# Performance work log

Hardware: AMD Instinct MI355X
Metric: run time of the kernel (lower is better)

The kernel has to match this reference:

```python
"""One inference step of a hybrid conditioned decoder trunk (DEPTH layers + final RMSNorm), run for a prompt group and a sample group that share every weight.

Layer 2i  : macaron FFN/2 -> [GLA heads || multi-scale pooling groups] (one input proj, one output proj) -> FFN/2
Layer 2i+1: macaron FFN/2 -> [MLA heads || Conformer conv channels]    (one input proj, one output proj) -> FFN/2
Every sub-layer: RMSNorm, adaLN shift/scale from silu(c) @ W + b, gated residual (FFNs additionally weighted 1/2).

Inputs: x_prompt (BATCH,SEQ,D), x_sample (DEC_BATCH,DEC_SEQ,D),
  state_gla (N_EVEN,DEC_BATCH,GLA_HEADS,GLA_DK,GLA_DV), state_pool (N_EVEN,DEC_BATCH,POOL_HIST,POOL_WIDTH),
  cache_ckv (N_ODD,N_POOL,PAGE_SIZE,MLA_KV_RANK), cache_krope (N_ODD,N_POOL,PAGE_SIZE,MLA_ROPE),
  state_conv (N_ODD,DEC_BATCH,CONV_HIST,CONV_CH), page_table (DEC_BATCH,PAST_LEN//PAGE_SIZE) int32,
  c_prompt (BATCH,D), c_sample (DEC_BATCH,D), then weights.
Returns (y_prompt (BATCH,SEQ,D), y_sample (DEC_BATCH,DEC_SEQ,D),
  gla_prompt (N_EVEN,BATCH,4,64,128), gla_sample (N_EVEN,DEC_BATCH,4,64,128),
  pool_prompt (N_EVEN,BATCH,15,512), pool_sample (N_EVEN,DEC_BATCH,15,512),
  ckv_prompt (N_ODD,BATCH,SEQ,256), ckv_sample (N_ODD,DEC_BATCH,DEC_SEQ,256),
  krope_prompt (N_ODD,BATCH,SEQ,32), krope_sample (N_ODD,DEC_BATCH,DEC_SEQ,32),
  conv_prompt (N_ODD,BATCH,30,512), conv_sample (N_ODD,DEC_BATCH,30,512)).
ckv/krope rows are per-token rows in the layout of one slot of the paged pool.
"""
import jax, jax.numpy as jnp
from jax import lax
import numpy as np

D_MODEL = 1024
BATCH = 2
SEQ = 8192
DEPTH = 2
DEC_BATCH = 128
DEC_SEQ = 4
PAST_LEN = 8192
PAGE_SIZE = 128

N_EVEN = (DEPTH + 1) // 2
N_ODD = DEPTH // 2
N_MOD = 9
EPS = 1e-6
NEG = -1e30
GLA_HEADS = 4
GLA_DK = D_MODEL // 16
GLA_DV = D_MODEL // 8
GLA_GATE_RANK = 16
GLA_TAU = 16.0
GLA_CHUNK = 64
POOL_WINDOWS = (2, 4, 8, 16)
POOL_GROUP = D_MODEL // 8
POOL_WIDTH = len(POOL_WINDOWS) * POOL_GROUP
POOL_HIST = max(POOL_WINDOWS) - 1
MLA_HEADS = 8
MLA_Q_RANK = 3 * D_MODEL // 8
MLA_KV_RANK = D_MODEL // 4
MLA_NOPE = D_MODEL // 16
MLA_ROPE = D_MODEL // 32
MLA_V = D_MODEL // 16
MLA_SCALE = (MLA_NOPE + MLA_ROPE) ** -0.5
ROPE_BASE = 10000.0
Q_BLOCK = 128
CONV_WIDTH = 31
CONV_CH = D_MODEL // 2
CONV_HIST = CONV_WIDTH - 1
D_FF = 2816
EV_IN_SIZES = (GLA_HEADS * GLA_DK, GLA_HEADS * GLA_DK, GLA_HEADS * GLA_DV, GLA_HEADS * GLA_DV, GLA_GATE_RANK, POOL_WIDTH)
EV_IN = sum(EV_IN_SIZES)
EV_OUT = GLA_HEADS * GLA_DV + POOL_WIDTH
OD_IN_SIZES = (MLA_Q_RANK, MLA_KV_RANK, MLA_ROPE, 2 * CONV_CH)
OD_IN = sum(OD_IN_SIZES)
OD_OUT = MLA_HEADS * MLA_V + CONV_CH


def split_cols(z, sizes):
    idx = np.cumsum(sizes)[:-1].tolist()
    return jnp.split(z, idx, axis=-1)


def rmsnorm(x, g):
    xf = x.astype(jnp.float32)
    y = xf * lax.rsqrt(jnp.mean(xf * xf, axis=-1, keepdims=True) + EPS)
    return (y * g.astype(jnp.float32)).astype(x.dtype)


def layernorm(x, g, b):
    xf = x.astype(jnp.float32)
    mu = jnp.mean(xf, axis=-1, keepdims=True)
    var = jnp.mean(jnp.square(xf - mu), axis=-1, keepdims=True)
    y = (xf - mu) * lax.rsqrt(var + EPS)
    return (y * g.astype(jnp.float32) + b.astype(jnp.float32)).astype(x.dtype)


def rope(x, pos):
    half = x.shape[-1] // 2
    freqs = ROPE_BASE ** (-jnp.arange(half, dtype=jnp.float32) / half)
    ang = pos.astype(jnp.float32)[:, None] * freqs[None, :]
    shape = (pos.shape[0],) + (1,) * (x.ndim - 3) + (half,)
    cos = jnp.cos(ang).reshape(shape)
    sin = jnp.sin(ang).reshape(shape)
    xf = x.astype(jnp.float32)
    x1, x2 = xf[..., :half], xf[..., half:]
    return jnp.concatenate([x1 * cos - x2 * sin, x2 * cos + x1 * sin], axis=-1).astype(x.dtype)


def modulate(x, g, shift, scale):
    return rmsnorm(x, g) * (1.0 + scale[:, None, :]) + shift[:, None, :]


def swiglu(h, w1, w3, w2):
    return (jax.nn.silu(h @ w1) * (h @ w3)) @ w2


def gla_recurrence(q, k, v, log_a, s0):
    '''Gated linear attention S_t = diag(a_t) S_{t-1} + k_t^T v_t, o_t = q_t S_t, in chunk form (exact per token).
    q, k, log_a: (B,T,H,DK); v: (B,T,H,DV); s0: (B,H,DK,DV).'''
    B, T, H, _ = q.shape
    DV = v.shape[-1]
    C = GLA_CHUNK if T % GLA_CHUNK == 0 else T
    n = T // C

    def chunks(t):
        return t.astype(jnp.float32).reshape(B, n, C, H, t.shape[-1]).transpose(1, 0, 3, 2, 4)

    causal = jnp.tril(jnp.ones((C, C), dtype=bool))

    def step(S, inp):
        qc, kc, vc, ac = inp
        b = jnp.cumsum(ac, axis=2)
        b_last = b[:, :, -1:, :]
        qi = qc * jnp.exp(b)
        ki = kc * jnp.exp(-b)
        att = jnp.where(causal, jnp.einsum('bhtk,bhsk->bhts', qi, ki), 0.0)
        o = jnp.einsum('bhtk,bhkv->bhtv', qi, S) + jnp.einsum('bhts,bhsv->bhtv', att, vc)
        S = jnp.exp(b_last)[:, :, 0, :, None] * S + jnp.einsum('bhsk,bhsv->bhkv', kc * jnp.exp(b_last - b), vc)
        return S, o

    S, o = lax.scan(step, s0.astype(jnp.float32), (chunks(q), chunks(k), chunks(v), chunks(log_a)))
    o = o.transpose(1, 0, 3, 2, 4).reshape(B, T, H, DV)
    return o.astype(v.dtype), S.astype(s0.dtype)


def pool_mix(u, hist, p0, pool_w, pool_scale):
    '''Causal multi-scale pooling: group g takes the trailing mean over POOL_WINDOWS[g] positions (cumsum form), minus the token.
    u: (B,T,POOL_WIDTH); hist: (B,POOL_HIST,POOL_WIDTH) previous rows (zeros before position 0).'''
    B, T, _ = u.shape
    L = POOL_HIST
    full = jnp.concatenate([hist, u], axis=1)
    cs = jnp.cumsum(full.astype(jnp.float32), axis=1)
    cs = jnp.concatenate([jnp.zeros((B, 1, POOL_WIDTH), jnp.float32), cs], axis=1)
    t = jnp.arange(T)
    means = []
    for g, w in enumerate(POOL_WINDOWS):
        sl = slice(g * POOL_GROUP, (g + 1) * POOL_GROUP)
        win = cs[:, L + 1:, sl] - cs[:, L + 1 - w:L + 1 - w + T, sl]
        cnt = jnp.minimum(p0 + t + 1, w).astype(jnp.float32)
        means.append(win / cnt[None, :, None])
    pooled = jnp.concatenate(means, axis=-1).astype(u.dtype) - u
    mixed = jnp.einsum('btgc,gcd->btgd', pooled.reshape(B, T, len(POOL_WINDOWS), POOL_GROUP), pool_w)
    return mixed.reshape(B, T, POOL_WIDTH) * pool_scale, full[:, -L:]


def even_mixer(h, s0, hist, p0, w_in, gate_w2, gate_b, out_norm, pool_w, pool_scale, w_out):
    B, T, _ = h.shape
    q, k, v, r, g_low, u = split_cols(h @ w_in, EV_IN_SIZES)
    log_a = jax.nn.log_sigmoid((g_low @ gate_w2 + gate_b).astype(jnp.float32)) / GLA_TAU
    hd = lambda t, d: t.reshape(B, T, GLA_HEADS, d)
    o, S = gla_recurrence(hd(q, GLA_DK) * (GLA_DK ** -0.5), hd(k, GLA_DK), hd(v, GLA_DV), hd(log_a, GLA_DK), s0)
    o = rmsnorm(o, out_norm.reshape(GLA_HEADS, GLA_DV)).reshape(B, T, GLA_HEADS * GLA_DV) * jax.nn.silu(r)
    pooled, hist_new = pool_mix(u, hist, p0, pool_w, pool_scale)
    y = jnp.concatenate([o, pooled], axis=-1) @ w_out
    return y, S, hist_new


def mla_scores(q_lat, q_rope, ckv, kr):
    s = jnp.einsum('bqhr,bkr->bhqk', q_lat, ckv, preferred_element_type=jnp.float32)
    s = s + jnp.einsum('bqhd,bkd->bhqk', q_rope, kr, preferred_element_type=jnp.float32)
    return s * MLA_SCALE


def mla_prompt(q_lat, q_rope, ckv, kr):
    B, T, H, R = q_lat.shape
    blk = Q_BLOCK if T % Q_BLOCK == 0 else T
    nb = T // blk
    kpos = jnp.arange(T)

    def one(args):
        ql, qr, qpos = args
        s = mla_scores(ql, qr, ckv, kr)
        s = jnp.where(kpos[None, :] <= qpos[:, None], s, NEG)
        p = jax.nn.softmax(s, axis=-1).astype(ckv.dtype)
        return jnp.einsum('bhqk,bkr->bqhr', p, ckv)

    to_blocks = lambda t: t.reshape((B, nb, blk) + t.shape[2:]).swapaxes(0, 1)
    out = lax.map(one, (to_blocks(q_lat), to_blocks(q_rope), kpos.reshape(nb, blk)))
    return out.swapaxes(0, 1).reshape(B, T, H, R)


def mla_sample(q_lat, q_rope, ckv, kr, past_ckv, past_kr):
    T = q_lat.shape[1]
    P = past_ckv.shape[1]
    s_past = mla_scores(q_lat, q_rope, past_ckv, past_kr)
    s_new = mla_scores(q_lat, q_rope, ckv, kr)
    s_new = jnp.where(jnp.tril(jnp.ones((T, T), dtype=bool)), s_new, NEG)
    p = jax.nn.softmax(jnp.concatenate([s_past, s_new], axis=-1), axis=-1).astype(ckv.dtype)
    return (jnp.einsum('bhqk,bkr->bqhr', p[..., :P], past_ckv)
            + jnp.einsum('bhqk,bkr->bqhr', p[..., P:], ckv))


def odd_mixer(h, conv_hist, p0, past, w_in, q_norm, w_uq, kv_norm, w_uk, w_uv,
              conv_w, conv_b, conv_norm_g, conv_norm_b, w_out):
    B, T, _ = h.shape
    cq, ckv_raw, kr_raw, glu = split_cols(h @ w_in, OD_IN_SIZES)
    pos = p0 + jnp.arange(T)
    q = (rmsnorm(cq, q_norm) @ w_uq).reshape(B, T, MLA_HEADS, MLA_NOPE + MLA_ROPE)
    q_nope, q_rope = q[..., :MLA_NOPE], rope(q[..., MLA_NOPE:], pos)
    q_lat = jnp.einsum('bthd,rhd->bthr', q_nope, w_uk)
    ckv = rmsnorm(ckv_raw, kv_norm)
    kr = rope(kr_raw, pos)
    if past is None:
        lat = mla_prompt(q_lat, q_rope, ckv, kr)
    else:
        lat = mla_sample(q_lat, q_rope, ckv, kr, past[0], past[1])
    attn = jnp.einsum('bthr,rhv->bthv', lat, w_uv).reshape(B, T, MLA_HEADS * MLA_V)
    a, gt = jnp.split(glu, 2, axis=-1)
    u = a * jax.nn.sigmoid(gt)
    full = jnp.concatenate([conv_hist, u], axis=1)
    cv = lax.conv_general_dilated(full, conv_w[:, None, :], window_strides=(1,), padding='VALID',
                                  dimension_numbers=('NWC', 'WIO', 'NWC'), feature_group_count=CONV_CH)
    cv = jax.nn.silu(layernorm(cv + conv_b, conv_norm_g, conv_norm_b))
    y = jnp.concatenate([attn, cv], axis=-1) @ w_out
    return y, ckv, kr, full[:, -CONV_HIST:]


def forward(x, c, p0, gla_init, pool_init, conv_init, mla_past, p):
    B = x.shape[0]
    new_gla, new_pool, new_ckv, new_kr, new_conv = [], [], [], [], []
    for layer in range(DEPTH):
        mod = (jax.nn.silu(c) @ p['ada_w'][layer] + p['ada_b'][layer]).reshape(B, N_MOD, D_MODEL)
        h = modulate(x, p['norm_g'][layer, 0], mod[:, 0], mod[:, 1])
        x = x + 0.5 * mod[:, 2][:, None, :] * swiglu(h, p['ffn_w1'][layer, 0], p['ffn_w3'][layer, 0], p['ffn_w2'][layer, 0])
        h = modulate(x, p['norm_g'][layer, 1], mod[:, 3], mod[:, 4])
        i = layer // 2
        if layer % 2 == 0:
            y, S, hist = even_mixer(h, gla_init[i], pool_init[i], p0, p['ev_w_in'][i], p['ev_gate_w2'][i], p['ev_gate_b'][i],
                                    p['ev_out_norm'][i], p['ev_pool_w'][i], p['ev_pool_scale'][i], p['ev_w_out'][i])
            new_gla.append(S)
            new_pool.append(hist)
        else:
            past = None if mla_past is None else mla_past[i]
            y, ckv, kr, chist = odd_mixer(h, conv_init[i], p0, past, p['od_w_in'][i], p['od_q_norm'][i], p['od_w_uq'][i],
                                          p['od_kv_norm'][i], p['od_w_uk'][i], p['od_w_uv'][i], p['od_conv_w'][i],
                                          p['od_conv_b'][i], p['od_conv_norm_g'][i], p['od_conv_norm_b'][i], p['od_w_out'][i])
            new_ckv.append(ckv)
            new_kr.append(kr)
            new_conv.append(chist)
        x = x + mod[:, 5][:, None, :] * y
        h = modulate(x, p['norm_g'][layer, 2], mod[:, 6], mod[:, 7])
        x = x + 0.5 * mod[:, 8][:, None, :] * swiglu(h, p['ffn_w1'][layer, 1], p['ffn_w3'][layer, 1], p['ffn_w2'][layer, 1])
    y = rmsnorm(x, p['final_norm'])
    return (y, jnp.stack(new_gla), jnp.stack(new_pool), jnp.stack(new_ckv), jnp.stack(new_kr), jnp.stack(new_conv))


def setup_inputs(seed: int = 0) -> dict:
    key = jax.random.key(seed)
    ks = iter(jax.random.split(key, 64))
    nrm = lambda shape, s: jax.random.normal(next(ks), shape, jnp.float32) * s
    D = D_MODEL
    n_pages = PAST_LEN // PAGE_SIZE
    n_used = DEC_BATCH * n_pages
    n_pool = (5 * n_used + 3) // 4
    x_prompt = nrm((BATCH, SEQ, D), 1.0)
    x_sample = nrm((DEC_BATCH, DEC_SEQ, D), 1.0)
    state_gla = nrm((N_EVEN, DEC_BATCH, GLA_HEADS, GLA_DK, GLA_DV), 0.5)
    state_pool = nrm((N_EVEN, DEC_BATCH, POOL_HIST, POOL_WIDTH), 1.0)
    cache_ckv = nrm((N_ODD, n_pool, PAGE_SIZE, MLA_KV_RANK), 1.0)
    cache_krope = nrm((N_ODD, n_pool, PAGE_SIZE, MLA_ROPE), 1.0)
    state_conv = nrm((N_ODD, DEC_BATCH, CONV_HIST, CONV_CH), 0.5)
    page_table = jax.random.permutation(next(ks), n_pool)[:n_used].astype(jnp.int32).reshape(DEC_BATCH, n_pages)
    c_prompt = nrm((BATCH, D), 1.0)
    c_sample = nrm((DEC_BATCH, D), 1.0)
    return {
        'x_prompt': x_prompt, 'x_sample': x_sample,
        'state_gla': state_gla, 'state_pool': state_pool,
        'cache_ckv': cache_ckv, 'cache_krope': cache_krope, 'state_conv': state_conv,
        'page_table': page_table, 'c_prompt': c_prompt, 'c_sample': c_sample,
        'ada_w': nrm((DEPTH, D, N_MOD * D), D ** -0.5),
        'ada_b': nrm((DEPTH, N_MOD * D), 0.02),
        'norm_g': 1.0 + nrm((DEPTH, 3, D), 0.02),
        'ffn_w1': nrm((DEPTH, 2, D, D_FF), D ** -0.5),
        'ffn_w3': nrm((DEPTH, 2, D, D_FF), D ** -0.5),
        'ffn_w2': nrm((DEPTH, 2, D_FF, D), D_FF ** -0.5),
        'ev_w_in': nrm((N_EVEN, D, EV_IN), D ** -0.5),
        'ev_gate_w2': nrm((N_EVEN, GLA_GATE_RANK, GLA_HEADS * GLA_DK), GLA_GATE_RANK ** -0.5),
        'ev_gate_b': nrm((N_EVEN, GLA_HEADS * GLA_DK), 0.02),
        'ev_out_norm': 1.0 + nrm((N_EVEN, GLA_HEADS * GLA_DV), 0.02),
        'ev_pool_w': nrm((N_EVEN, len(POOL_WINDOWS), POOL_GROUP, POOL_GROUP), POOL_GROUP ** -0.5),
        'ev_pool_scale': 1.0 + nrm((N_EVEN, POOL_WIDTH), 0.1),
        'ev_w_out': nrm((N_EVEN, EV_OUT, D), EV_OUT ** -0.5),
        'od_w_in': nrm((N_ODD, D, OD_IN), D ** -0.5),
        'od_q_norm': 1.0 + nrm((N_ODD, MLA_Q_RANK), 0.02),
        'od_w_uq': nrm((N_ODD, MLA_Q_RANK, MLA_HEADS * (MLA_NOPE + MLA_ROPE)), MLA_Q_RANK ** -0.5),
        'od_kv_norm': 1.0 + nrm((N_ODD, MLA_KV_RANK), 0.02),
        'od_w_uk': nrm((N_ODD, MLA_KV_RANK, MLA_HEADS, MLA_NOPE), MLA_KV_RANK ** -0.5),
        'od_w_uv': nrm((N_ODD, MLA_KV_RANK, MLA_HEADS, MLA_V), MLA_KV_RANK ** -0.5),
        'od_conv_w': nrm((N_ODD, CONV_WIDTH, CONV_CH), CONV_WIDTH ** -0.5),
        'od_conv_b': nrm((N_ODD, CONV_CH), 0.02),
        'od_conv_norm_g': 1.0 + nrm((N_ODD, CONV_CH), 0.02),
        'od_conv_norm_b': nrm((N_ODD, CONV_CH), 0.02),
        'od_w_out': nrm((N_ODD, OD_OUT, D), OD_OUT ** -0.5),
        'final_norm': 1.0 + nrm((D,), 0.02),
    }


def reference(x_prompt, x_sample, state_gla, state_pool, cache_ckv, cache_krope, state_conv, page_table,
              c_prompt, c_sample, ada_w, ada_b, norm_g, ffn_w1, ffn_w3, ffn_w2,
              ev_w_in, ev_gate_w2, ev_gate_b, ev_out_norm, ev_pool_w, ev_pool_scale, ev_w_out,
              od_w_in, od_q_norm, od_w_uq, od_kv_norm, od_w_uk, od_w_uv, od_conv_w, od_conv_b,
              od_conv_norm_g, od_conv_norm_b, od_w_out, final_norm):
    p = dict(ada_w=ada_w, ada_b=ada_b, norm_g=norm_g, ffn_w1=ffn_w1, ffn_w3=ffn_w3, ffn_w2=ffn_w2,
             ev_w_in=ev_w_in, ev_gate_w2=ev_gate_w2, ev_gate_b=ev_gate_b, ev_out_norm=ev_out_norm,
             ev_pool_w=ev_pool_w, ev_pool_scale=ev_pool_scale, ev_w_out=ev_w_out,
             od_w_in=od_w_in, od_q_norm=od_q_norm, od_w_uq=od_w_uq, od_kv_norm=od_kv_norm,
             od_w_uk=od_w_uk, od_w_uv=od_w_uv, od_conv_w=od_conv_w, od_conv_b=od_conv_b,
             od_conv_norm_g=od_conv_norm_g, od_conv_norm_b=od_conv_norm_b, od_w_out=od_w_out,
             final_norm=final_norm)
    B = x_prompt.shape[0]
    DB = x_sample.shape[0]
    dt = x_prompt.dtype
    gla0 = jnp.zeros((N_EVEN, B, GLA_HEADS, GLA_DK, GLA_DV), state_gla.dtype)
    pool0 = jnp.zeros((N_EVEN, B, POOL_HIST, POOL_WIDTH), dt)
    conv0 = jnp.zeros((N_ODD, B, CONV_HIST, CONV_CH), dt)
    y_prompt, gla_p, pool_p, ckv_p, kr_p, conv_p = forward(x_prompt, c_prompt, 0, gla0, pool0, conv0, None, p)
    past_len = page_table.shape[1] * cache_ckv.shape[2]
    mla_past = [(cache_ckv[i, page_table].reshape(DB, past_len, MLA_KV_RANK),
                 cache_krope[i, page_table].reshape(DB, past_len, MLA_ROPE)) for i in range(N_ODD)]
    y_sample, gla_s, pool_s, ckv_s, kr_s, conv_s = forward(x_sample, c_sample, past_len, state_gla, state_pool,
                                                           state_conv, mla_past, p)
    return (y_prompt, y_sample, gla_p, gla_s, pool_p, pool_s, ckv_p, ckv_s, kr_p, kr_s, conv_p, conv_s)
```

## Files before the change

kernel.hip:

```cpp
#include <hip/hip_runtime.h>
#include <cstdio>
#include <cstdint>
#define GAS __attribute__((address_space(1)))
#define LAS __attribute__((address_space(3)))
constexpr int DM = 1024, MP = 16384, MS = 512, MT = MP + MS, TP = 8192, NBAT = 130, FF = 2816;
constexpr int MODLD = 18432;
constexpr int ZE = 2304, ZO = 1792;
constexpr float QSCALE = 0.10206207261596577f * 1.4426950408889634f;
__device__ __forceinline__ int bidx(int row) { return row < MP ? (row >> 13) : 2 + ((row - MP) >> 2); }
__device__ __forceinline__ int posof(int row) { return row < MP ? (row & (TP - 1)) : TP + ((row - MP) & 3); }
__device__ __forceinline__ float bf2f(unsigned short b) { return __uint_as_float(((unsigned)b) << 16); }
__device__ __forceinline__ unsigned f2bf(float f) { unsigned u = __builtin_bit_cast(unsigned, f); return (u + 0x7fffu + ((u >> 16) & 1u)) >> 16; }
__device__ __forceinline__ unsigned pk2(float lo, float hi) { return f2bf(lo) | (f2bf(hi) << 16); }
__device__ __forceinline__ float sigmoidf_(float x) { return __builtin_amdgcn_rcpf(1.0f + __expf(-x)); }
__device__ __forceinline__ float siluf_(float x) { return x * __builtin_amdgcn_rcpf(1.0f + __expf(-x)); }
namespace pg8 {
#define PG8_LAS __attribute__((address_space(3)))
typedef unsigned short bf16_t;
typedef short bf16x8 __attribute__((ext_vector_type(8)));
typedef float f32x4 __attribute__((ext_vector_type(4)));
typedef unsigned u32x4 __attribute__((ext_vector_type(4)));
constexpr int BM = 256, BK = 64, HALF = 128, HTB = HALF * BK * 2  , STAGE_BYTES = 8 * HTB, NXCD = 8, WGM = 8;

__host__ __device__ __forceinline__ int lds_byte(int r, int c) { const int st = (r >> 4) * 2 + (c >> 5), rr = r & 15, cc = c & 31, ob = rr * 64 + cc * 2; return st * 1024 + (ob ^ (((ob >> 9) & 1) << 5)); }
__host__ __device__ __forceinline__ void stage_rc(int b, int& R, int& C) { const int st = b / 1024, sb = b % 1024, swz = sb ^ (((sb >> 9) & 1) << 5); R = (st >> 1) * 16 + swz / 64; C = (st & 1) * 32 + (swz % 64) / 2; }
__host__ __device__ __forceinline__ int perm32(int rho) { const int n = rho >> 4, i = rho & 15; return 8 * (i >> 2) + 4 * n + (i & 3); }

struct Unit { int pm, pn, koff; };
struct Gemm { const bf16_t* A; const bf16_t* Bt; int M, N, K, lda, ldb; };

struct StaticOrder {
    int nM, nN, nwg, G, c;
    __host__ __device__ void init(int M, int N, int G_, int c_) { nM = M / BM; nN = N / BM; nwg = nM * nN; G = G_; c = c_; }
    __host__ __device__ bool next(int i, Unit& u) const {
        const long L = (long)i * G + c; if (L >= nwg) return false;
        int wgid = (int)L; { const int q = nwg / NXCD, r = nwg % NXCD, xcd = wgid % NXCD, off = wgid / NXCD; wgid = (xcd < r ? xcd * (q + 1) : r * (q + 1) + (xcd - r) * q) + off; }
        const int nig = WGM * nN, gid = wgid / nig, fm = gid * WGM, gsz = (nM - fm) < WGM ? (nM - fm) : WGM;
        u.pm = fm + ((wgid % nig) % gsz); u.pn = (wgid % nig) / gsz; u.koff = 0; return true;
    }
    __device__ __forceinline__ void a_ready(const Unit&) const {}
    __device__ __forceinline__ void done(const Unit&) const {}
};
struct SplitKOrder {
    int pm0, nP, nN, nch, kc, G, c;
    __device__ bool next(int i, Unit& u) const { const int j = i * G + c; if (j >= nP * nN * nch) return false; const int ch = j % nch, t = j / nch; u.pn = t % nN; u.pm = pm0 + t / nN; u.koff = ch * kc; return true; }
    __device__ __forceinline__ void a_ready(const Unit&) const {}
    __device__ __forceinline__ void done(const Unit&) const {}
};

__device__ __forceinline__ unsigned cvt_pk_bf16(float lo, float hi) { unsigned r; asm volatile("v_cvt_pk_bf16_f32 %0, %1, %2" : "=v"(r) : "v"(lo), "v"(hi)); return r; }

struct EpiPlain {
    static constexpr bool PERM = true, AFTER_DRAIN = false;
    bf16_t* O; int ldc;
    __device__ __forceinline__ void operator()(const f32x4 (&acc)[2][2][4][2], const Unit& u, int wr, int wc, int fr, int fq) const {
        const int row0 = u.pm * BM + wr * 64 + fr, col0 = u.pn * BM + wc * 32 + 8 * fq;
#pragma unroll
        for (int ai = 0; ai < 2; ++ai)
#pragma unroll
            for (int m = 0; m < 4; ++m) { bf16_t* rowp = O + (size_t)(row0 + ai * HALF + m * 16) * ldc + col0;
#pragma unroll
                for (int bj = 0; bj < 2; ++bj) { const f32x4 v0 = acc[ai][bj][m][0], v1 = acc[ai][bj][m][1];
                    u32x4 w; w.x = cvt_pk_bf16(v0[0], v0[1]); w.y = cvt_pk_bf16(v0[2], v0[3]); w.z = cvt_pk_bf16(v1[0], v1[1]); w.w = cvt_pk_bf16(v1[2], v1[3]);
                    *(u32x4*)(rowp + bj * HALF) = w; } }
    }
};
struct EpiSwiglu {
    static constexpr bool PERM = true, AFTER_DRAIN = false;
    bf16_t* O; int ldc;
    __device__ __forceinline__ void operator()(const f32x4 (&acc)[2][2][4][2], const Unit& u, int wr, int wc, int fr, int fq) const {
        const int row0 = u.pm * BM + wr * 64 + fr, col0 = u.pn * HALF + wc * 32 + 8 * fq;
#pragma unroll
        for (int ai = 0; ai < 2; ++ai)
#pragma unroll
            for (int m = 0; m < 4; ++m) { bf16_t* rowp = O + (size_t)(row0 + ai * HALF + m * 16) * ldc + col0;
                float o[8];
#pragma unroll
                for (int n = 0; n < 2; ++n)
#pragma unroll
                    for (int e = 0; e < 4; ++e) { const float g = acc[ai][0][m][n][e], uu = acc[ai][1][m][n][e]; o[n * 4 + e] = siluf_(g) * uu; }
                u32x4 w; w.x = cvt_pk_bf16(o[0], o[1]); w.y = cvt_pk_bf16(o[2], o[3]); w.z = cvt_pk_bf16(o[4], o[5]); w.w = cvt_pk_bf16(o[6], o[7]);
                *(u32x4*)rowp = w; }
    }
};
struct EpiRes {
    static constexpr bool PERM = false, AFTER_DRAIN = false;
    const float* bp; const float* bs; float* out; const float* gate; float coef;
    __device__ __forceinline__ void operator()(const f32x4 (&acc)[2][2][4][2], const Unit& u, int wr, int wc, int fr, int fq) const {
#pragma unroll
        for (int ai = 0; ai < 2; ++ai)
#pragma unroll
            for (int m = 0; m < 4; ++m) { const int row = u.pm * BM + ai * HALF + wr * 64 + m * 16 + fr; const int b = bidx(row);
                const float* base = (row < MP ? bp : bs) + (size_t)row * DM; const float* gr = gate + (size_t)b * MODLD; float* orow = out + (size_t)row * DM;
#pragma unroll
                for (int bj = 0; bj < 2; ++bj)
#pragma unroll
                    for (int n = 0; n < 2; ++n) { const int col = u.pn * BM + bj * HALF + wc * 32 + n * 16 + 4 * fq;
                        const f32x4 xin = *(const f32x4*)(base + col), g = *(const f32x4*)(gr + col);
                        *(f32x4*)(orow + col) = xin + (g * coef) * acc[ai][bj][m][n]; } }
    }
};
struct EpiPartial {
    static constexpr bool PERM = false, AFTER_DRAIN = false;
    float* slab;
    __device__ __forceinline__ void operator()(const f32x4 (&acc)[2][2][4][2], const Unit& u, int wr, int wc, int fr, int fq) const {
        float* sb = slab + (size_t)(u.koff >> 8) * (MS * DM);
#pragma unroll
        for (int ai = 0; ai < 2; ++ai)
#pragma unroll
            for (int m = 0; m < 4; ++m) { const int row = u.pm * BM + ai * HALF + wr * 64 + m * 16 + fr - MP; float* orow = sb + (size_t)row * DM;
#pragma unroll
                for (int bj = 0; bj < 2; ++bj)
#pragma unroll
                    for (int n = 0; n < 2; ++n) { const int col = u.pn * BM + bj * HALF + wc * 32 + n * 16 + 4 * fq; *(f32x4*)(orow + col) = acc[ai][bj][m][n]; } }
    }
};
struct EpiMod {
    static constexpr bool PERM = false, AFTER_DRAIN = false;
    float* out; const float* bias;
    __device__ __forceinline__ void operator()(const f32x4 (&acc)[2][2][4][2], const Unit& u, int wr, int wc, int fr, int fq) const {
#pragma unroll
        for (int ai = 0; ai < 2; ++ai)
#pragma unroll
            for (int m = 0; m < 4; ++m) { const int row = u.pm * BM + ai * HALF + wr * 64 + m * 16 + fr; float* orow = out + (size_t)row * MODLD;
#pragma unroll
                for (int bj = 0; bj < 2; ++bj)
#pragma unroll
                    for (int n = 0; n < 2; ++n) { const int col = u.pn * BM + bj * HALF + wc * 32 + n * 16 + 4 * fq;
                        *(f32x4*)(orow + col) = acc[ai][bj][m][n] + *(const f32x4*)(bias + col); } }
    }
};
struct EpiQ {
    static constexpr bool PERM = false, AFTER_DRAIN = false;
    bf16_t* O; const float* rt;
    __device__ __forceinline__ void operator()(const f32x4 (&acc)[2][2][4][2], const Unit& u, int wr, int wc, int fr, int fq) const {
        typedef unsigned u32x2 __attribute__((ext_vector_type(2)));
#pragma unroll
        for (int ai = 0; ai < 2; ++ai)
#pragma unroll
            for (int m = 0; m < 4; ++m) { const int row = u.pm * BM + ai * HALF + wr * 64 + m * 16 + fr; const int pos = posof(row);
                const float* rtp = rt + (size_t)pos * 32 + 8 * fq;
#pragma unroll
                for (int bj = 0; bj < 2; ++bj) { const int gc0 = u.pn * BM + bj * HALF + wc * 32; const bool isrope = (gc0 % 96) == 64;
                    f32x4 v0 = acc[ai][bj][m][0] * QSCALE, v1 = acc[ai][bj][m][1] * QSCALE;
                    if (isrope) { const f32x4 cs0 = *(const f32x4*)(rtp), cs1 = *(const f32x4*)(rtp + 4);
                        const float c[4] = {cs0[0], cs0[2], cs1[0], cs1[2]}, s[4] = {cs0[1], cs0[3], cs1[1], cs1[3]};
                        f32x4 a, b;
#pragma unroll
                        for (int e = 0; e < 4; ++e) { a[e] = v0[e] * c[e] - v1[e] * s[e]; b[e] = v1[e] * c[e] + v0[e] * s[e]; }
                        v0 = a; v1 = b; }
                    bf16_t* p = O + (size_t)row * 768 + gc0 + 4 * fq;
                    u32x2 w0; w0.x = cvt_pk_bf16(v0[0], v0[1]); w0.y = cvt_pk_bf16(v0[2], v0[3]); *(u32x2*)p = w0;
                    u32x2 w1; w1.x = cvt_pk_bf16(v1[0], v1[1]); w1.y = cvt_pk_bf16(v1[2], v1[3]); *(u32x2*)(p + 16) = w1; }
                asm volatile("" ::: "memory"); }
    }
};

template <class Epi, class Sched, bool ALIGN_EPI = false, bool SP2 = false>
__device__ __forceinline__ void gemm_phase(PG8_LAS unsigned char* lds, const Gemm g, const Sched& S, const Epi& E) {
    int tid = threadIdx.x; asm volatile("" : "+v"(tid));
    const int wid = __builtin_amdgcn_readfirstlane(tid >> 6), lane = tid & 63, wr = wid >> 2, wc = wid & 3, fr = lane & 15, fq = lane >> 4;
    const int K = g.K, nt = K / BK;
    unsigned voffA[2], voffB[2];
#pragma unroll
    for (int i = 0; i < 2; ++i) { int R, C; stage_rc(tid * 16 + i * 8192, R, C); const int Rb = Epi::PERM ? ((R & ~31) + perm32(R & 31)) : R;
        voffA[i] = (unsigned)(R * g.lda + C) * 2u; voffB[i] = (unsigned)(Rb * g.ldb + C) * 2u; }
    const size_t kstep = (size_t)(BK * 2);
    const int lda = g.lda, ldb = g.ldb;
    const size_t hstepA = (size_t)HALF * lda * 2, hstepB = (size_t)HALF * ldb * 2;
    const size_t tstepA = 2 * hstepA, tstepB = 2 * hstepB;
    const unsigned ldsw = (unsigned)wid * 1024u;
    const int aoff = lds_byte(wr * 64 + fr, fq * 8), boff = lds_byte(wc * 32 + fr, fq * 8);
#define PG8_SA(b, h) (((b) * 2 + (h)) * HTB)
#define PG8_SB(b, h) ((4 + (b) * 2 + (h)) * HTB)
#define PG8_STAGE(bufoff, gbase, voff) do { _Pragma("unroll") for (int _i = 0; _i < 2; ++_i) \
        __builtin_amdgcn_global_load_lds((const unsigned*)((const char*)(gbase) + (voff)[_i]), (PG8_LAS unsigned*)(lds + (bufoff) + ldsw + _i * 8192), 16, 0, 0); } while (0)
#define PG8_LDA(dst, b, h) do { _Pragma("unroll") for (int m = 0; m < 4; ++m) _Pragma("unroll") for (int k = 0; k < 2; ++k) dst[m][k] = *(const PG8_LAS bf16x8*)(lds + PG8_SA(b, h) + aoff + m * 2048 + k * 1024); } while (0)
#define PG8_LDB(dst, b, h) do { _Pragma("unroll") for (int n = 0; n < 2; ++n) _Pragma("unroll") for (int k = 0; k < 2; ++k) dst[n][k] = *(const PG8_LAS bf16x8*)(lds + PG8_SB(b, h) + boff + n * 2048 + k * 1024); } while (0)
#define PG8_MMA(ai, bj, At, Bt) do { __builtin_amdgcn_s_setprio(1); _Pragma("unroll") for (int m = 0; m < 4; ++m) _Pragma("unroll") for (int n = 0; n < 2; ++n) _Pragma("unroll") for (int k = 0; k < 2; ++k) \
        acc[ai][bj][m][n] = __builtin_amdgcn_mfma_f32_16x16x32_bf16(Bt[n][k], At[m][k], acc[ai][bj][m][n], 0, 0, 0); __builtin_amdgcn_s_setprio(0); } while (0)
#define PG8_WAIT_V(n) asm volatile("s_waitcnt vmcnt(" #n ")" ::: "memory")
#define PG8_WAIT_L(n) asm volatile("s_waitcnt lgkmcnt(" #n ")" ::: "memory")
#define PG8_BAR __builtin_amdgcn_s_barrier()
#define PG8_SCHED __builtin_amdgcn_sched_barrier(0)
    Unit cur, nxt; int ui = 0;
    if (!S.next(0, cur)) return;
    f32x4 acc[2][2][4][2];
#pragma unroll
    for (int a = 0; a < 2; ++a)
#pragma unroll
        for (int b = 0; b < 2; ++b)
#pragma unroll
            for (int m = 0; m < 4; ++m)
#pragma unroll
                for (int n = 0; n < 2; ++n) acc[a][b][m][n] = (f32x4){0.f, 0.f, 0.f, 0.f};
    bf16x8 At[4][2], B0[2][2], B1[2][2];
    const char* cA = (const char*)g.A + (size_t)cur.pm * tstepA + (size_t)cur.koff * 2; const char* cB = (const char*)g.Bt + (size_t)cur.pn * tstepB + (size_t)cur.koff * 2;
    S.a_ready(cur);
    if constexpr (SP2) {
        PG8_STAGE(PG8_SB(0, 0), cB, voffB); PG8_STAGE(PG8_SB(0, 1), cB + hstepB, voffB); PG8_STAGE(PG8_SA(0, 0), cA, voffA); PG8_STAGE(PG8_SA(0, 1), cA + hstepA, voffA);
        if (wr == 1) PG8_BAR;
        PG8_WAIT_V(2); PG8_BAR;
        PG8_STAGE(PG8_SB(1, 0), cB + kstep, voffB); PG8_STAGE(PG8_SA(1, 0), cA + kstep, voffA); PG8_STAGE(PG8_SB(1, 1), cB + hstepB + kstep, voffB);
        PG8_WAIT_V(6); PG8_BAR;
    } else {
        PG8_STAGE(PG8_SB(0, 0), cB, voffB); PG8_STAGE(PG8_SA(0, 0), cA, voffA); PG8_STAGE(PG8_SB(0, 1), cB + hstepB, voffB); PG8_STAGE(PG8_SA(0, 1), cA + hstepA, voffA);
        if (wr == 1) PG8_BAR;
        PG8_WAIT_V(4); PG8_BAR;
        PG8_STAGE(PG8_SB(1, 0), cB + kstep, voffB); PG8_STAGE(PG8_SA(1, 0), cA + kstep, voffA); PG8_STAGE(PG8_SB(1, 1), cB + hstepB + kstep, voffB);
        PG8_WAIT_V(6); PG8_BAR;
    }
    for (;;) {
        const bool has_next = S.next(ui + 1, nxt);
        const char* nA = has_next ? (const char*)g.A + (size_t)nxt.pm * tstepA + (size_t)nxt.koff * 2 : cA; const char* nB = has_next ? (const char*)g.Bt + (size_t)nxt.pn * tstepB + (size_t)nxt.koff * 2 : cB;
        for (int t = 0; t < nt; t += 2) {
            const bool last = (t == nt - 2);
            const char* a1 = cA + (size_t)(t + 1) * kstep;
            const char* a2 = last ? nA : cA + (size_t)(t + 2) * kstep; const char* b2 = last ? nB : cB + (size_t)(t + 2) * kstep;
            const char* a3 = a2 + kstep; const char* b3 = b2 + kstep;
            if (last && has_next) S.a_ready(nxt);
            if constexpr (SP2) {
            PG8_LDB(B0, 0, 0); PG8_LDB(B1, 0, 1); PG8_SCHED; PG8_LDA(At, 0, 0); PG8_STAGE(PG8_SA(1, 1), a1 + hstepA, voffA);
            PG8_WAIT_V(8); PG8_WAIT_L(0); PG8_BAR; PG8_MMA(0, 0, At, B0); PG8_MMA(0, 1, At, B1); PG8_BAR; PG8_SCHED;
            PG8_LDA(At, 0, 1); PG8_STAGE(PG8_SB(0, 0), b2, voffB); PG8_STAGE(PG8_SB(0, 1), b2 + hstepB, voffB); PG8_STAGE(PG8_SA(0, 0), a2, voffA);
            PG8_WAIT_V(8); PG8_WAIT_L(0); PG8_BAR; PG8_MMA(1, 0, At, B0); PG8_MMA(1, 1, At, B1); PG8_BAR; PG8_SCHED;
            PG8_LDB(B0, 1, 0); PG8_LDB(B1, 1, 1); PG8_SCHED; PG8_LDA(At, 1, 0); PG8_STAGE(PG8_SA(0, 1), a2 + hstepA, voffA);
            PG8_WAIT_V(8); PG8_WAIT_L(0); PG8_BAR; PG8_MMA(0, 0, At, B0); PG8_MMA(0, 1, At, B1); PG8_BAR; PG8_SCHED;
            PG8_LDA(At, 1, 1); PG8_STAGE(PG8_SB(1, 0), b3, voffB); PG8_STAGE(PG8_SB(1, 1), b3 + hstepB, voffB); PG8_STAGE(PG8_SA(1, 0), a3, voffA);
            PG8_WAIT_V(8); PG8_WAIT_L(0); PG8_BAR; PG8_MMA(1, 0, At, B0); PG8_MMA(1, 1, At, B1); PG8_BAR; PG8_SCHED;
            } else {
            PG8_LDB(B0, 0, 0); PG8_SCHED; PG8_LDA(At, 0, 0); PG8_STAGE(PG8_SA(1, 1), a1 + hstepA, voffA);
            PG8_WAIT_L(8); PG8_BAR; PG8_WAIT_L(0); PG8_MMA(0, 0, At, B0); PG8_BAR; PG8_SCHED;
            PG8_LDB(B1, 0, 1); PG8_STAGE(PG8_SB(0, 0), b2, voffB);
            PG8_BAR; PG8_WAIT_L(0); PG8_MMA(0, 1, At, B1); PG8_BAR;
            PG8_LDA(At, 0, 1); PG8_STAGE(PG8_SA(0, 0), a2, voffA);
            PG8_BAR; PG8_WAIT_L(0); PG8_MMA(1, 0, At, B0); PG8_BAR; PG8_SCHED;
            PG8_STAGE(PG8_SB(0, 1), b2 + hstepB, voffB);
            PG8_WAIT_V(6); PG8_BAR; PG8_MMA(1, 1, At, B1); PG8_BAR;
            PG8_LDB(B0, 1, 0); PG8_SCHED; PG8_LDA(At, 1, 0); PG8_STAGE(PG8_SA(0, 1), a2 + hstepA, voffA);
            PG8_WAIT_L(8); PG8_BAR; PG8_WAIT_L(0); PG8_MMA(0, 0, At, B0); PG8_BAR; PG8_SCHED;
            PG8_LDB(B1, 1, 1); PG8_STAGE(PG8_SB(1, 0), b3, voffB);
            PG8_BAR; PG8_WAIT_L(0); PG8_MMA(0, 1, At, B1); PG8_BAR;
            PG8_LDA(At, 1, 1); PG8_STAGE(PG8_SA(1, 0), a3, voffA);
            PG8_BAR; PG8_WAIT_L(0); PG8_MMA(1, 0, At, B0); PG8_BAR; PG8_SCHED;
            PG8_STAGE(PG8_SB(1, 1), b3 + hstepB, voffB);
            PG8_WAIT_V(6); PG8_BAR; PG8_MMA(1, 1, At, B1); PG8_BAR;
            }
        }
        if constexpr (ALIGN_EPI) { if (wr == 0) PG8_BAR; }
        if constexpr (!Epi::AFTER_DRAIN) { E(acc, cur, wr, wc, fr, fq); S.done(cur); }
        if (!has_next) break;
#pragma unroll
        for (int a = 0; a < 2; ++a)
#pragma unroll
            for (int b = 0; b < 2; ++b)
#pragma unroll
                for (int m = 0; m < 4; ++m)
#pragma unroll
                    for (int n = 0; n < 2; ++n) acc[a][b][m][n] = (f32x4){0.f, 0.f, 0.f, 0.f};
        cur = nxt; cA = nA; cB = nB; ++ui;
        if constexpr (ALIGN_EPI) { if (wr == 1) PG8_BAR; }
    }
    PG8_WAIT_V(0);
    if constexpr (!ALIGN_EPI) { if (wr == 0) PG8_BAR; }
    PG8_BAR;
    if constexpr (Epi::AFTER_DRAIN) { E.fused(acc, cur, wr, wc, fr, fq, lds, wid, lane); S.done(cur); }
#undef PG8_SA
#undef PG8_SB
#undef PG8_STAGE
#undef PG8_LDA
#undef PG8_LDB
#undef PG8_MMA
#undef PG8_WAIT_V
#undef PG8_WAIT_L
#undef PG8_BAR
#undef PG8_SCHED
}
}
constexpr size_t MiB = 1u << 20;
constexpr size_t WS_CTL = 0, CTL_ZERO_BYTES = 1 * MiB;
constexpr size_t WS_W13T = 2 * MiB, W13T_STRIDE = 11 * MiB;
constexpr size_t WS_W2T = 46 * MiB, W2T_STRIDE = 5767168;
constexpr size_t WS_EVIN = 68 * MiB, WS_EVOUT = 73 * MiB, WS_ODIN = 75 * MiB, WS_ODOUT = 79 * MiB, WS_WUQ = 81 * MiB, WS_WKV = 82 * MiB;
constexpr size_t WS_ADAT = 83 * MiB, WS_SC = 119 * MiB, WS_RT = 120 * MiB, WS_MOD = 122 * MiB;
constexpr size_t WS_X = 140 * MiB, WS_H = 206 * MiB, WS_ACT = 239 * MiB, WS_Z = 330 * MiB, WS_OP = 405 * MiB;
constexpr size_t WS_US = 438 * MiB, WS_DS = 470 * MiB, WS_CQN = 471 * MiB, WS_CKVB = 484 * MiB, WS_KRB = 493 * MiB, WS_Q = 495 * MiB, WS_KV = 520 * MiB;
constexpr size_t WS_PART = 552 * MiB, WS_QD = 586 * MiB, WS_SLAB = 592 * MiB, WS_DUMMY = 616 * MiB, WS_END = 682 * MiB;
constexpr int NSPLIT = 8, PART_F = 32 * 256 + 64;
constexpr size_t O_Y = 0, O_GLAP = 17301504, O_GLAS = O_GLAP + 65536, O_POOLP = O_GLAS + 4194304, O_POOLS = O_POOLP + 15360, O_CKV = O_POOLS + 983040,
                 O_KR = O_CKV + 4325376, O_CONVP = O_KR + 540672, O_CONVS = O_CONVP + 30720, O_END = O_CONVS + 1966080;
constexpr int CW_TMO = 0, CW_CODE = 1, CW_BAR = 4096;
constexpr int RING_BYTES = 131072, LDSCTL_OFF = RING_BYTES, MISC_OFF = LDSCTL_OFF + 320, LDS_BYTES = 147456;
constexpr int NWAVES = 8;

typedef unsigned short bf16;
typedef unsigned v4u __attribute__((ext_vector_type(4)));
typedef unsigned v2u __attribute__((ext_vector_type(2)));
typedef float f32x4 __attribute__((ext_vector_type(4)));
typedef float f32x2 __attribute__((ext_vector_type(2)));
typedef float f32x16 __attribute__((ext_vector_type(16)));
typedef short bf16x8 __attribute__((ext_vector_type(8)));
typedef short s16x4 __attribute__((ext_vector_type(4)));
typedef GAS unsigned gu32;
#define RLX_AGENT __ATOMIC_RELAXED, __HIP_MEMORY_SCOPE_AGENT
#define LDS_WAIT() asm volatile("s_waitcnt lgkmcnt(0)" ::: "memory")
#define VM_WAIT() asm volatile("s_waitcnt vmcnt(0)" ::: "memory")


#ifndef PROBE_DUP
#define PROBE_DUP 0u
#endif
__device__ __forceinline__ int opaque_int(int v) { asm volatile("" : "+s"(v)); return v; }
#define NREP(n) ((((PROBE_DUP) >> (n)) & 1u) ? opaque_int(2) : 1)

#define XB_TMO      128
#define XB_XCNT(j)  (256  + 64 * (j))
#define XB_XSUB(j)  (1280 + 64 * (j))
#define XB_XGEN(j)  (2304 + 64 * (j))
#define XB_TOP      3328
#define XB_TOPGEN   3392
#define XCD_BAR_WORDS 3456
#define XB_SPIN_CAP (1u << 18)

__device__ __forceinline__ unsigned xb_ld(unsigned* p)              { return __hip_atomic_load(p, __ATOMIC_RELAXED, __HIP_MEMORY_SCOPE_AGENT); }
__device__ __forceinline__ unsigned xb_add(unsigned* p, unsigned v) { return __hip_atomic_fetch_add(p, v, __ATOMIC_RELAXED, __HIP_MEMORY_SCOPE_AGENT); }
__device__ __forceinline__ unsigned xb_xcc_id() { return (unsigned)__builtin_amdgcn_s_getreg((3 << 11) | 20) & 0xFu; }
#define XB_SPIN(cond, bar) do { unsigned _sp = 0; while (cond) { __builtin_amdgcn_s_sleep(1); \
    if ((++_sp & 255u) == 0u) { if (xb_ld(&(bar)[XB_TMO])) break; if (_sp > XB_SPIN_CAP) { atomicAdd(&(bar)[XB_TMO], 1u); break; } } } } while (0)

struct XcdBarrier {
    unsigned* bar; unsigned x;
    volatile LAS unsigned* st;
};

__device__ __forceinline__ XcdBarrier xcd_barrier_post(unsigned* bar, volatile LAS unsigned* st) {
    XcdBarrier b; b.bar = bar; b.x = xb_xcc_id(); b.st = st;
    if (threadIdx.x == 0) (void)xb_add(&bar[XB_XCNT(b.x)], 1u);
    return b;
}
__device__ __forceinline__ void xcd_barrier_complete(unsigned* bar, unsigned x, unsigned& nloc, unsigned& nx) {
    const unsigned G = gridDim.x * gridDim.y * gridDim.z;
    unsigned sum, cnt, mine, sp = 0u;
    for (;;) {
        sum = 0u; cnt = 0u; mine = 0u;
#pragma unroll
        for (unsigned j = 0; j < 16; ++j) { const unsigned c = xb_ld(&bar[XB_XCNT(j)]); sum += c; cnt += (c > 0u) ? 1u : 0u; mine = (j == x) ? c : mine; }
        if (sum == G) break;
        __builtin_amdgcn_s_sleep(1);
        if ((++sp & 255u) == 0u) { if (xb_ld(&bar[XB_TMO])) break; if (sp > XB_SPIN_CAP) { atomicAdd(&bar[XB_TMO], 1u); break; } }
    }
    nloc = mine > 0u ? mine : 1u; nx = cnt > 0u ? cnt : 1u;
}

__device__ __forceinline__ void xcd_barrier(const XcdBarrier& b) {
    asm volatile("s_waitcnt vmcnt(0)" ::: "memory");
    __syncthreads();
    if (threadIdx.x == 0) {
        unsigned* bar = b.bar;
        __builtin_amdgcn_s_waitcnt(0);
        unsigned nloc = b.st[0], nx = b.st[1];
        if (nloc == 0u) { xcd_barrier_complete(bar, b.x, nloc, nx); b.st[0] = nloc; b.st[1] = nx; }
        const unsigned old = xb_add(&bar[XB_XSUB(b.x)], 1u);
        const unsigned gen = old / nloc;
        if (old + 1u == (gen + 1u) * nloc) {
            __builtin_amdgcn_fence(__ATOMIC_RELEASE, "agent");
            asm volatile("s_waitcnt vmcnt(0)" ::: "memory");
            const unsigned og = xb_add(&bar[XB_TOP], 1u);
            const unsigned tg = og / nx;
            if (og + 1u == (tg + 1u) * nx) xb_add(&bar[XB_TOPGEN], 1u);
            else XB_SPIN(xb_ld(&bar[XB_TOPGEN]) == tg, bar);
            __builtin_amdgcn_fence(__ATOMIC_ACQUIRE, "agent");
            xb_add(&bar[XB_XGEN(b.x)], 1u);
            asm volatile("s_waitcnt vmcnt(0)" ::: "memory");
        } else {
            XB_SPIN(xb_ld(&bar[XB_XGEN(b.x)]) == gen, bar);
            __builtin_amdgcn_fence(__ATOMIC_ACQUIRE, "agent");
            asm volatile("s_waitcnt vmcnt(0)" ::: "memory");
        }
    }
    __syncthreads();
}
struct Args { const void* in[35]; float* out; unsigned char* ws; int ph_lo, ph_hi, use_bar, k_q, k_kv, pad; };
struct Frame {
    LAS unsigned char* lds;
    volatile LAS unsigned* MISC;
    gu32* ctl;
    int tid, lane, wave, G, bx;
    unsigned char* ws; float* out;
};
__device__ __forceinline__ float wave_sum(float v) {
#pragma unroll
    for (int o = 1; o < 64; o <<= 1) v += __shfl_xor(v, o);
    return v;
}
__device__ __forceinline__ float half_sum(float v) {
#pragma unroll
    for (int o = 1; o < 32; o <<= 1) v += __shfl_xor(v, o);
    return v;
}
#define WS_PTR(T, off) ((T*)(F.ws + (off)))

enum { RM_ID = 0, RM_W1 = 1, RM_W3 = 2, RM_EVIN = 3 };
__device__ __forceinline__ int map_row(int mode, int n) {
    if (mode == RM_W1) return 256 * (n >> 7) + (n & 127);
    if (mode == RM_W3) return 256 * (n >> 7) + 128 + (n & 127);
    if (mode == RM_EVIN) return n < 1536 ? n : (n < 1552 ? 2048 + (n - 1536) : 1536 + (n - 1552));
    return n;
}
__device__ __forceinline__ void p0_transpose_item(const float* W, int N, bf16* WT, int ldk, int mode, LAS float* scr, int item, int lane) {
    const int nblk = (N + 31) / 32, kb = item / nblk, nb = item % nblk, k0 = 64 * kb, n0 = 32 * nb;
    const bool okc = (n0 + (lane & 31)) < N;
    float tv[32];
#pragma unroll
    for (int i = 0; i < 32; ++i) { const int kk = 2 * i + (lane >> 5); tv[i] = okc ? __builtin_nontemporal_load(W + (size_t)(k0 + kk) * N + n0 + (lane & 31)) : 0.f; }
#pragma unroll
    for (int i = 0; i < 32; ++i) { const int kk = 2 * i + (lane >> 5); scr[kk * 33 + (lane & 31)] = tv[i]; }
    LDS_WAIT(); asm volatile("" ::: "memory");
    const int c = lane & 7;
#pragma unroll
    for (int j = 0; j < 4; ++j) { const int n = (lane >> 3) + 8 * j; const LAS float* s = scr + (8 * c) * 33 + n;
        v4u o; o.x = pk2(s[0 * 33], s[1 * 33]); o.y = pk2(s[2 * 33], s[3 * 33]); o.z = pk2(s[4 * 33], s[5 * 33]); o.w = pk2(s[6 * 33], s[7 * 33]);
        if (n0 + n < N) *(GAS v4u*)(WT + (size_t)map_row(mode, n0 + n) * ldk + k0 + 8 * c) = o; }
    LDS_WAIT(); asm volatile("" ::: "memory");
}
__device__ __forceinline__ void p0_prologue(Frame& F, const Args& A) {
    LAS float* scr = (LAS float*)(F.lds + F.wave * 16384);
    const int gw = F.bx * NWAVES + F.wave, NGW = F.G * NWAVES;
    const float* ffn_w1 = (const float*)A.in[13]; const float* ffn_w3 = (const float*)A.in[14]; const float* ffn_w2 = (const float*)A.in[15];
    const float* ev_w_in = (const float*)A.in[16]; const float* ev_w_out = (const float*)A.in[22]; const float* od_w_in = (const float*)A.in[23]; const float* od_w_out = (const float*)A.in[33];
    const float* w_uq = (const float*)A.in[25]; const float* w_uk = (const float*)A.in[27]; const float* w_uv = (const float*)A.in[28]; const float* ada_w = (const float*)A.in[10];
    constexpr int I_W1 = 16 * 88, I_W2 = 44 * 32, I_FFN = 2 * I_W1 + I_W2;
    constexpr int I_EVIN = 16 * 65, I_EVOUT = 8 * 32, I_ODIN = 16 * 53, I_ODOUT = 16 * 32, I_UQ = 6 * 24, I_UK = 4 * 16, I_ADA = 16 * 288;
    constexpr int NITEMS = 4 * I_FFN + I_EVIN + I_EVOUT + I_ODIN + I_ODOUT + I_UQ + 2 * I_UK + 2 * I_ADA;
    for (int it = gw; it < NITEMS; it += NGW) {
        int r = it;
        if (r < 4 * I_FFN) { const int i = r / I_FFN; r -= i * I_FFN;
            bf16* w13 = WS_PTR(bf16, WS_W13T + (size_t)i * W13T_STRIDE); bf16* w2 = WS_PTR(bf16, WS_W2T + (size_t)i * W2T_STRIDE);
            if (r < I_W1) { p0_transpose_item(ffn_w1 + (size_t)i * DM * FF, FF, w13, DM, RM_W1, scr, r, F.lane); continue; } r -= I_W1;
            if (r < I_W1) { p0_transpose_item(ffn_w3 + (size_t)i * DM * FF, FF, w13, DM, RM_W3, scr, r, F.lane); continue; } r -= I_W1;
            p0_transpose_item(ffn_w2 + (size_t)i * FF * DM, DM, w2, FF, RM_ID, scr, r, F.lane); continue; }
        r -= 4 * I_FFN;
        if (r < I_EVIN) { p0_transpose_item(ev_w_in, 2064, WS_PTR(bf16, WS_EVIN), DM, RM_EVIN, scr, r, F.lane); continue; } r -= I_EVIN;
        if (r < I_EVOUT) { p0_transpose_item(ev_w_out, DM, WS_PTR(bf16, WS_EVOUT), DM, RM_ID, scr, r, F.lane); continue; } r -= I_EVOUT;
        if (r < I_ODIN) { p0_transpose_item(od_w_in, 1696, WS_PTR(bf16, WS_ODIN), DM, RM_ID, scr, r, F.lane); continue; } r -= I_ODIN;
        if (r < I_ODOUT) { p0_transpose_item(od_w_out, DM, WS_PTR(bf16, WS_ODOUT), DM, RM_ID, scr, r, F.lane); continue; } r -= I_ODOUT;
        if (r < I_UQ) { p0_transpose_item(w_uq, 768, WS_PTR(bf16, WS_WUQ), 384, RM_ID, scr, r, F.lane); continue; } r -= I_UQ;
        if (r < I_UK) { p0_transpose_item(w_uk, 512, WS_PTR(bf16, WS_WKV), 256, RM_ID, scr, r, F.lane); continue; } r -= I_UK;
        if (r < I_UK) { p0_transpose_item(w_uv, 512, WS_PTR(bf16, WS_WKV) + 512 * 256, 256, RM_ID, scr, r, F.lane); continue; } r -= I_UK;
        { const int l = r / I_ADA; r -= l * I_ADA; p0_transpose_item(ada_w + (size_t)l * DM * 9216, 9216, WS_PTR(bf16, WS_ADAT) + (size_t)l * 9216 * DM, DM, RM_ID, scr, r, F.lane); }
    }
    { constexpr int NZ = (240 + 96) * (DM / 8);
      for (int i = F.bx * 512 + F.tid; i < NZ; i += F.G * 512) { const int rr = i / (DM / 8), c8 = i % (DM / 8);
          bf16* dst = rr < 240 ? WS_PTR(bf16, WS_EVIN) + (size_t)(2064 + rr) * DM : WS_PTR(bf16, WS_ODIN) + (size_t)(1696 + rr - 240) * DM;
          *(GAS v4u*)(dst + c8 * 8) = (v4u){0u, 0u, 0u, 0u}; } }
    { const float* pool_w = (const float*)A.in[20]; const float* pool_scale = (const float*)A.in[21]; bf16* evo = WS_PTR(bf16, WS_EVOUT);
      for (int it = gw; it < 512; it += NGW) { const int g = it >> 7, c = it & 127;
          f32x4 acc[4] = {{0.f, 0.f, 0.f, 0.f}, {0.f, 0.f, 0.f, 0.f}, {0.f, 0.f, 0.f, 0.f}, {0.f, 0.f, 0.f, 0.f}};
          for (int d = 0; d < 128; ++d) { const float a = pool_w[(size_t)(g * 128 + c) * 128 + d] * pool_scale[g * 128 + d];
              const float* wr = ev_w_out + (size_t)(512 + g * 128 + d) * DM + 4 * F.lane;
#pragma unroll
              for (int j = 0; j < 4; ++j) acc[j] += a * *(const f32x4*)(wr + 256 * j); }
#pragma unroll
          for (int j = 0; j < 4; ++j)
#pragma unroll
              for (int e = 0; e < 4; ++e) evo[(size_t)(256 * j + 4 * F.lane + e) * DM + 512 + g * 128 + c] = (bf16)f2bf(acc[j][e]); } }
    { const float* cp = (const float*)A.in[8]; const float* cs = (const float*)A.in[9]; bf16* sc = WS_PTR(bf16, WS_SC);
      for (int r = gw; r < 256; r += NGW) { const float* src = r < 2 ? cp + (size_t)r * DM : cs + (size_t)(r - 2) * DM;
#pragma unroll
          for (int j = 0; j < 4; ++j) { f32x4 v = {0.f, 0.f, 0.f, 0.f}; if (r < NBAT) v = *(const f32x4*)(src + 4 * F.lane + 256 * j);
              v2u o; o.x = r < NBAT ? pk2(siluf_(v[0]), siluf_(v[1])) : 0u; o.y = r < NBAT ? pk2(siluf_(v[2]), siluf_(v[3])) : 0u;
              *(GAS v2u*)(sc + (size_t)r * DM + 4 * F.lane + 256 * j) = o; } } }
    { const f32x4* xs = (const f32x4*)A.in[1]; f32x4* xd = (f32x4*)(WS_PTR(float, WS_X) + (size_t)MP * DM);
      for (int i = F.bx * 512 + F.tid; i < MS * DM / 4; i += F.G * 512) xd[i] = xs[i]; }
    { float* rt = WS_PTR(float, WS_RT);
      for (int i = F.bx * 512 + F.tid; i < 8196 * 16; i += F.G * 512) { const int pos = i >> 4, k = i & 15;
          const float freq = exp2f(-(float)k * 0.8304820237218406f);    const float ang = (float)pos * freq; float s, c; sincosf(ang, &s, &c);
          *(f32x2*)(rt + 2 * (size_t)i) = (f32x2){c, s}; } }
}

__device__ __forceinline__ void nm_phase(Frame& F, const float* bp, const float* bs, const float* g, const float* modsh, bf16* H, float* X, const float* slab, int nch, const float* pgate, float pcoef) {
    const int gw = F.bx * NWAVES + F.wave, NGW = F.G * NWAVES;
    f32x4 gv[4];
#pragma unroll
    for (int j = 0; j < 4; ++j) gv[j] = *(const f32x4*)(g + 4 * F.lane + 256 * j);
    for (int row = gw; row < MP; row += 2 * NGW) {
        const int row2 = row + NGW; const bool has2 = row2 < MP; const int r2 = has2 ? row2 : row;
        const float* xa = bp + (size_t)row * DM + 4 * F.lane; const float* xb = bp + (size_t)r2 * DM + 4 * F.lane;
        const float* ma = modsh + (size_t)(row >> 13) * MODLD + 4 * F.lane; const float* mb = modsh + (size_t)(r2 >> 13) * MODLD + 4 * F.lane;
        f32x4 va[4], vb[4], sha[4], sca[4], shb[4], scb[4]; float sa = 0.f, sb = 0.f;
#pragma unroll
        for (int j = 0; j < 4; ++j) { va[j] = *(const f32x4*)(xa + 256 * j); vb[j] = *(const f32x4*)(xb + 256 * j); }
#pragma unroll
        for (int j = 0; j < 4; ++j) { sha[j] = *(const f32x4*)(ma + 256 * j); sca[j] = *(const f32x4*)(ma + DM + 256 * j); shb[j] = *(const f32x4*)(mb + 256 * j); scb[j] = *(const f32x4*)(mb + DM + 256 * j); }
#pragma unroll
        for (int j = 0; j < 4; ++j) { sa += (va[j][0] * va[j][0] + va[j][1] * va[j][1]) + (va[j][2] * va[j][2] + va[j][3] * va[j][3]); sb += (vb[j][0] * vb[j][0] + vb[j][1] * vb[j][1]) + (vb[j][2] * vb[j][2] + vb[j][3] * vb[j][3]); }
#pragma unroll
        for (int o = 1; o < 64; o <<= 1) { sa += __shfl_xor(sa, o); sb += __shfl_xor(sb, o); }
        const float ra = 1.0f / sqrtf(sa * (1.0f / DM) + 1e-6f), rb2 = 1.0f / sqrtf(sb * (1.0f / DM) + 1e-6f);
#pragma unroll
        for (int j = 0; j < 4; ++j) { const f32x4 h = (va[j] * ra) * gv[j] * (sca[j] + 1.0f) + sha[j]; v2u o; o.x = pk2(h[0], h[1]); o.y = pk2(h[2], h[3]);
            *(GAS v2u*)(H + (size_t)row * DM + 4 * F.lane + 256 * j) = o; }
        if (has2) {
#pragma unroll
            for (int j = 0; j < 4; ++j) { const f32x4 h = (vb[j] * rb2) * gv[j] * (scb[j] + 1.0f) + shb[j]; v2u o; o.x = pk2(h[0], h[1]); o.y = pk2(h[2], h[3]);
                *(GAS v2u*)(H + (size_t)row2 * DM + 4 * F.lane + 256 * j) = o; } }
    }
    for (int row = MP + gw; row < MT; row += NGW) {
        const float* xr = bs + (size_t)row * DM + 4 * F.lane;
        f32x4 v[4]; float ss = 0.f;
#pragma unroll
        for (int j = 0; j < 4; ++j) v[j] = *(const f32x4*)(xr + 256 * j);
        if (nch > 0) { f32x4 a[4] = {{0.f, 0.f, 0.f, 0.f}, {0.f, 0.f, 0.f, 0.f}, {0.f, 0.f, 0.f, 0.f}, {0.f, 0.f, 0.f, 0.f}};
            for (int k = 0; k < nch; ++k) { const float* sp = slab + ((size_t)k * MS + (row - MP)) * DM + 4 * F.lane;
#pragma unroll
                for (int j = 0; j < 4; ++j) a[j] += *(const f32x4*)(sp + 256 * j); }
            const float* gp = pgate + (size_t)bidx(row) * MODLD + 4 * F.lane;
#pragma unroll
            for (int j = 0; j < 4; ++j) { v[j] += (*(const f32x4*)(gp + 256 * j) * pcoef) * a[j]; *(f32x4*)(X + (size_t)row * DM + 4 * F.lane + 256 * j) = v[j]; } }
#pragma unroll
        for (int j = 0; j < 4; ++j) ss += (v[j][0] * v[j][0] + v[j][1] * v[j][1]) + (v[j][2] * v[j][2] + v[j][3] * v[j][3]);
        const float rstd = 1.0f / sqrtf(wave_sum(ss) * (1.0f / DM) + 1e-6f);
        const float* mrow = modsh + (size_t)bidx(row) * MODLD + 4 * F.lane;
#pragma unroll
        for (int j = 0; j < 4; ++j) { const f32x4 sh = *(const f32x4*)(mrow + 256 * j), sc = *(const f32x4*)(mrow + DM + 256 * j);
            const f32x4 h = (v[j] * rstd) * gv[j] * (sc + 1.0f) + sh;
            v2u o; o.x = pk2(h[0], h[1]); o.y = pk2(h[2], h[3]);
            *(GAS v2u*)(H + (size_t)row * DM + 4 * F.lane + 256 * j) = o; }
    }
}
__device__ __forceinline__ void final_phase(Frame& F, const float* X, const float* g, float* out, const float* slab, int nch, const float* pgate, float pcoef) {
    const int gw = F.bx * NWAVES + F.wave, NGW = F.G * NWAVES;
    f32x4 gv[4];
#pragma unroll
    for (int j = 0; j < 4; ++j) gv[j] = *(const f32x4*)(g + 4 * F.lane + 256 * j);
    for (int row = gw; row < MT; row += NGW) {
        const float* xr = X + (size_t)row * DM + 4 * F.lane;
        f32x4 v[4]; float ss = 0.f;
#pragma unroll
        for (int j = 0; j < 4; ++j) v[j] = *(const f32x4*)(xr + 256 * j);
        if (row >= MP) { f32x4 a[4] = {{0.f, 0.f, 0.f, 0.f}, {0.f, 0.f, 0.f, 0.f}, {0.f, 0.f, 0.f, 0.f}, {0.f, 0.f, 0.f, 0.f}};
            for (int k = 0; k < nch; ++k) { const float* sp = slab + ((size_t)k * MS + (row - MP)) * DM + 4 * F.lane;
#pragma unroll
                for (int j = 0; j < 4; ++j) a[j] += *(const f32x4*)(sp + 256 * j); }
            const float* gp = pgate + (size_t)bidx(row) * MODLD + 4 * F.lane;
#pragma unroll
            for (int j = 0; j < 4; ++j) v[j] += (*(const f32x4*)(gp + 256 * j) * pcoef) * a[j]; }
#pragma unroll
        for (int j = 0; j < 4; ++j) ss += (v[j][0] * v[j][0] + v[j][1] * v[j][1]) + (v[j][2] * v[j][2] + v[j][3] * v[j][3]);
        const float rstd = 1.0f / sqrtf(wave_sum(ss) * (1.0f / DM) + 1e-6f);
#pragma unroll
        for (int j = 0; j < 4; ++j) *(f32x4*)(out + (size_t)row * DM + 4 * F.lane + 256 * j) = (v[j] * rstd) * gv[j];
    }
}
__device__ __forceinline__ float logsig16(float x) { return (fminf(x, 0.f) - __logf(1.0f + __expf(-fabsf(x)))) * (1.0f / 16.0f); }
__device__ __forceinline__ void gla_cumdecay(Frame& F, const bf16* Z, int row0, int h, const float* gate_w2, const float* gate_b, LAS float* bcs, LAS float* gl, LAS float* seg) {
    const int tid = F.tid;
    { const int t = tid >> 3, j2 = (tid & 7) * 2; const unsigned w = *(const unsigned*)(Z + (size_t)(row0 + t) * ZE + 2048 + j2);
      gl[t * 16 + j2] = bf2f((unsigned short)(w & 0xffffu)); gl[t * 16 + j2 + 1] = bf2f((unsigned short)(w >> 16)); }
    __syncthreads();
    { const int t = tid >> 3, dk8 = (tid & 7) * 8; float x[8];
      { const f32x4 b0 = *(const f32x4*)(gate_b + h * 64 + dk8), b1 = *(const f32x4*)(gate_b + h * 64 + dk8 + 4);
#pragma unroll
        for (int e = 0; e < 4; ++e) { x[e] = b0[e]; x[4 + e] = b1[e]; } }
#pragma unroll
      for (int j = 0; j < 16; ++j) { const float gv = gl[t * 16 + j]; const f32x4 w0 = *(const f32x4*)(gate_w2 + j * 256 + h * 64 + dk8), w1 = *(const f32x4*)(gate_w2 + j * 256 + h * 64 + dk8 + 4);
#pragma unroll
          for (int e = 0; e < 4; ++e) { x[e] += gv * w0[e]; x[4 + e] += gv * w1[e]; } }
#pragma unroll
      for (int e = 0; e < 8; ++e) bcs[t * 64 + dk8 + e] = logsig16(x[e]); }
    __syncthreads();
    { const int dk = tid & 63, sg = tid >> 6; float run = 0.f;
#pragma unroll
      for (int i = 0; i < 8; ++i) { run += bcs[(sg * 8 + i) * 64 + dk]; bcs[(sg * 8 + i) * 64 + dk] = run; }
      seg[sg * 64 + dk] = run; }
    __syncthreads();
    { const int dk = tid & 63, sg = tid >> 6; float pre = 0.f;
      for (int s = 0; s < sg; ++s) pre += seg[s * 64 + dk];
#pragma unroll
      for (int i = 0; i < 8; ++i) bcs[(sg * 8 + i) * 64 + dk] += pre; }
    __syncthreads();
}
__device__ __forceinline__ void gla_g1_unit(Frame& F, const Args& A, int unit) {
    const bf16* Z = WS_PTR(bf16, WS_Z); float* US = WS_PTR(float, WS_US); float* DS = WS_PTR(float, WS_DS);
    int tid = threadIdx.x; asm volatile("" : "+v"(tid)); F.tid = tid; F.lane = tid & 63; F.wave = __builtin_amdgcn_readfirstlane(tid >> 6);
    const int bh = unit >> 7, n = unit & 127, b = bh >> 2, h = bh & 3, row0 = b * TP + n * 64;
    LAS float* bcs = (LAS float*)F.lds; LAS float* kk = bcs + 4096; LAS float* vv = kk + 4096; LAS float* gl = vv + 8192; LAS float* seg = gl + 1024;
    gla_cumdecay(F, Z, row0, h, (const float*)A.in[17], (const float*)A.in[18], bcs, gl, seg);
    { const int s = tid >> 3, dk8 = (tid & 7) * 8; const v4u kw = *(const v4u*)(Z + (size_t)(row0 + s) * ZE + 256 + h * 64 + dk8);
#pragma unroll
      for (int e = 0; e < 4; ++e) { const unsigned w = kw[e]; const int d0 = dk8 + 2 * e;
          kk[s * 64 + d0] = bf2f((unsigned short)(w & 0xffffu)) * __expf(bcs[63 * 64 + d0] - bcs[s * 64 + d0]);
          kk[s * 64 + d0 + 1] = bf2f((unsigned short)(w >> 16)) * __expf(bcs[63 * 64 + d0 + 1] - bcs[s * 64 + d0 + 1]); }
      const int dv16 = (tid & 7) * 16;
#pragma unroll
      for (int q = 0; q < 2; ++q) { const v4u vw = *(const v4u*)(Z + (size_t)(row0 + s) * ZE + 512 + h * 128 + dv16 + 8 * q);
#pragma unroll
          for (int e = 0; e < 4; ++e) { vv[s * 128 + dv16 + 8 * q + 2 * e] = bf2f((unsigned short)(vw[e] & 0xffffu)); vv[s * 128 + dv16 + 8 * q + 2 * e + 1] = bf2f((unsigned short)(vw[e] >> 16)); } }
      if (tid < 64) DS[(size_t)unit * 64 + tid] = __expf(bcs[63 * 64 + tid]); }
    __syncthreads();
    { const int dkq = tid >> 5, dvq = tid & 31; f32x4 acc[4] = {{0.f, 0.f, 0.f, 0.f}, {0.f, 0.f, 0.f, 0.f}, {0.f, 0.f, 0.f, 0.f}, {0.f, 0.f, 0.f, 0.f}};
#pragma unroll 4
      for (int s = 0; s < 64; ++s) { const f32x4 a = *(const LAS f32x4*)(kk + s * 64 + 4 * dkq), bv = *(const LAS f32x4*)(vv + s * 128 + 4 * dvq);
#pragma unroll
          for (int i = 0; i < 4; ++i) acc[i] += a[i] * bv; }
#pragma unroll
      for (int i = 0; i < 4; ++i) *(f32x4*)(US + ((size_t)unit * 64 + 4 * dkq + i) * 128 + 4 * dvq) = acc[i]; }
    __syncthreads();
}
__device__ __forceinline__ void gla_g2_phase(Frame& F) {
    float* US = WS_PTR(float, WS_US); const float* DS = WS_PTR(float, WS_DS); float* outp = F.out + O_GLAP;
    for (int gid = F.bx * 512 + F.tid; gid < 8 * 8192; gid += F.G * 512) {
        const int bh = gid >> 13, e = gid & 8191, dk = e >> 7;
        float* up = US + (size_t)bh * 128 * 8192 + e; const float* dp = DS + (size_t)bh * 128 * 64 + dk; float S = 0.f;
        for (int n0 = 0; n0 < 128; n0 += 8) { float uu[8], dd[8];
#pragma unroll
            for (int i = 0; i < 8; ++i) { uu[i] = up[(size_t)(n0 + i) * 8192]; dd[i] = dp[(n0 + i) * 64]; }
#pragma unroll
            for (int i = 0; i < 8; ++i) { up[(size_t)(n0 + i) * 8192] = S; S = dd[i] * S + uu[i]; } }
        outp[gid] = S;
    }
}
__device__ __forceinline__ void gla_g3_unit(Frame& F, const Args& A, int unit) {
    const bf16* Z = WS_PTR(bf16, WS_Z); const float* US = WS_PTR(float, WS_US); bf16* OP = WS_PTR(bf16, WS_OP);
    int tid = threadIdx.x; asm volatile("" : "+v"(tid)); F.tid = tid; F.lane = tid & 63; F.wave = __builtin_amdgcn_readfirstlane(tid >> 6);
    const int bh = unit >> 7, n = unit & 127, b = bh >> 2, h = bh & 3, row0 = b * TP + n * 64;
    LAS float* bcs = (LAS float*)F.lds; LAS float* attT = bcs;
    LAS float* qiT = bcs + 4096; LAS float* kiT = qiT + 4096; LAS float* vv = kiT + 4096; LAS float* Sst = vv + 8192; LAS float* gl = Sst + 8192; LAS float* seg = gl + 1024;
    gla_cumdecay(F, Z, row0, h, (const float*)A.in[17], (const float*)A.in[18], bcs, gl, seg);
    { const int t = tid >> 3, dk8 = (tid & 7) * 8;
      const v4u qw = *(const v4u*)(Z + (size_t)(row0 + t) * ZE + h * 64 + dk8), kw = *(const v4u*)(Z + (size_t)(row0 + t) * ZE + 256 + h * 64 + dk8);
#pragma unroll
      for (int e = 0; e < 4; ++e) { const int d0 = dk8 + 2 * e; const float b0 = bcs[t * 64 + d0], b1 = bcs[t * 64 + d0 + 1];
          qiT[d0 * 64 + t] = 0.125f * bf2f((unsigned short)(qw[e] & 0xffffu)) * __expf(b0); qiT[(d0 + 1) * 64 + t] = 0.125f * bf2f((unsigned short)(qw[e] >> 16)) * __expf(b1);
          kiT[d0 * 64 + t] = bf2f((unsigned short)(kw[e] & 0xffffu)) * __expf(-b0); kiT[(d0 + 1) * 64 + t] = bf2f((unsigned short)(kw[e] >> 16)) * __expf(-b1); }
      const int dv16 = (tid & 7) * 16;
#pragma unroll
      for (int q = 0; q < 2; ++q) { const v4u vw = *(const v4u*)(Z + (size_t)(row0 + t) * ZE + 512 + h * 128 + dv16 + 8 * q);
#pragma unroll
          for (int e = 0; e < 4; ++e) { vv[t * 128 + dv16 + 8 * q + 2 * e] = bf2f((unsigned short)(vw[e] & 0xffffu)); vv[t * 128 + dv16 + 8 * q + 2 * e + 1] = bf2f((unsigned short)(vw[e] >> 16)); } }
#pragma unroll
      for (int j = 0; j < 4; ++j) *(LAS f32x4*)(Sst + 4 * (tid + 512 * j)) = *(const f32x4*)(US + (size_t)unit * 8192 + 4 * (tid + 512 * j)); }
    __syncthreads();
    { const int t4 = tid >> 5, s2 = tid & 31; f32x4 a0 = {0.f, 0.f, 0.f, 0.f}, a1 = {0.f, 0.f, 0.f, 0.f};
#pragma unroll 4
      for (int dk = 0; dk < 64; ++dk) { const f32x4 qv = *(const LAS f32x4*)(qiT + dk * 64 + 4 * t4); const f32x2 kv = *(const LAS f32x2*)(kiT + dk * 64 + 2 * s2);
          a0 += qv * kv[0]; a1 += qv * kv[1]; }
#pragma unroll
      for (int i = 0; i < 4; ++i) { if (2 * s2 > 4 * t4 + i) a0[i] = 0.f; if (2 * s2 + 1 > 4 * t4 + i) a1[i] = 0.f; }
      *(LAS f32x4*)(attT + (2 * s2) * 64 + 4 * t4) = a0; *(LAS f32x4*)(attT + (2 * s2 + 1) * 64 + 4 * t4) = a1; }
    __syncthreads();
    { const int t4 = tid >> 5, dvq = tid & 31; f32x4 o[4] = {{0.f, 0.f, 0.f, 0.f}, {0.f, 0.f, 0.f, 0.f}, {0.f, 0.f, 0.f, 0.f}, {0.f, 0.f, 0.f, 0.f}};
#pragma unroll 4
      for (int dk = 0; dk < 64; ++dk) { const f32x4 qv = *(const LAS f32x4*)(qiT + dk * 64 + 4 * t4), sv = *(const LAS f32x4*)(Sst + dk * 128 + 4 * dvq);
#pragma unroll
          for (int i = 0; i < 4; ++i) o[i] += qv[i] * sv; }
      const int smax = 4 * t4 + 3;
      for (int s = 0; s <= smax; ++s) { const f32x4 av = *(const LAS f32x4*)(attT + s * 64 + 4 * t4), v4 = *(const LAS f32x4*)(vv + s * 128 + 4 * dvq);
#pragma unroll
          for (int i = 0; i < 4; ++i) o[i] += av[i] * v4; }
      const f32x4 gn = *(const f32x4*)((const float*)A.in[19] + h * 128 + 4 * dvq);
#pragma unroll
      for (int i = 0; i < 4; ++i) { const float ss = half_sum((o[i][0] * o[i][0] + o[i][1] * o[i][1]) + (o[i][2] * o[i][2] + o[i][3] * o[i][3]));
          const float rstd = 1.0f / sqrtf(ss * (1.0f / 128.0f) + 1e-6f); const int row = row0 + 4 * t4 + i;
          const v2u rw = *(const v2u*)(Z + (size_t)row * ZE + 1024 + h * 128 + 4 * dvq);
          const float r0 = bf2f((unsigned short)(rw.x & 0xffffu)), r1 = bf2f((unsigned short)(rw.x >> 16)), r2 = bf2f((unsigned short)(rw.y & 0xffffu)), r3 = bf2f((unsigned short)(rw.y >> 16));
          v2u ow; ow.x = pk2(o[i][0] * rstd * gn[0] * siluf_(r0), o[i][1] * rstd * gn[1] * siluf_(r1)); ow.y = pk2(o[i][2] * rstd * gn[2] * siluf_(r2), o[i][3] * rstd * gn[3] * siluf_(r3));
          *(GAS v2u*)(OP + (size_t)row * DM + h * 128 + 4 * dvq) = ow; } }
    __syncthreads();
}
__device__ __forceinline__ void gla_sample_unit(Frame& F, const Args& A, int unit) {
    const bf16* Z = WS_PTR(bf16, WS_Z); bf16* OP = WS_PTR(bf16, WS_OP);
    const float* gate_w2 = (const float*)A.in[17]; const float* gate_b = (const float*)A.in[18]; const float* S0g = (const float*)A.in[2] + (size_t)unit * 8192; float* Sout = F.out + O_GLAS + (size_t)unit * 8192;
    int tid = threadIdx.x; asm volatile("" : "+v"(tid)); F.tid = tid; F.lane = tid & 63; F.wave = __builtin_amdgcn_readfirstlane(tid >> 6);
    const int b = unit >> 2, h = unit & 3, row0 = MP + 4 * b;
    LAS float* S0 = (LAS float*)F.lds; LAS float* bc = S0 + 8192; LAS float* qi = bc + 256; LAS float* ki = qi + 256; LAS float* kk = ki + 256; LAS float* vv = kk + 256; LAS float* att = vv + 512; LAS float* gl = att + 16; LAS float* red = gl + 64;
#pragma unroll
    for (int j = 0; j < 4; ++j) *(LAS f32x4*)(S0 + 4 * (tid + 512 * j)) = *(const f32x4*)(S0g + 4 * (tid + 512 * j));
    if (tid < 64) gl[tid] = bf2f(Z[(size_t)(row0 + (tid >> 4)) * ZE + 2048 + (tid & 15)]);
    vv[tid] = bf2f(Z[(size_t)(row0 + (tid >> 7)) * ZE + 512 + h * 128 + (tid & 127)]);
    __syncthreads();
    if (tid < 256) { const int t = tid >> 6, dk = tid & 63; float x = gate_b[h * 64 + dk];
#pragma unroll
        for (int j = 0; j < 16; ++j) x += gl[t * 16 + j] * gate_w2[j * 256 + h * 64 + dk];
        bc[t * 64 + dk] = logsig16(x); }
    __syncthreads();
    if (tid < 64) { float run = 0.f;
#pragma unroll
        for (int t = 0; t < 4; ++t) { run += bc[t * 64 + tid]; bc[t * 64 + tid] = run; } }
    __syncthreads();
    if (tid < 256) { const int t = tid >> 6, dk = tid & 63; const float bb = bc[t * 64 + dk], bl = bc[3 * 64 + dk];
        const float qv = bf2f(Z[(size_t)(row0 + t) * ZE + h * 64 + dk]), kv = bf2f(Z[(size_t)(row0 + t) * ZE + 256 + h * 64 + dk]);
        qi[t * 64 + dk] = 0.125f * qv * __expf(bb); ki[t * 64 + dk] = kv * __expf(-bb); kk[t * 64 + dk] = kv * __expf(bl - bb); }
    __syncthreads();
    if (tid < 16) { const int t = tid >> 2, s = tid & 3; float a = 0.f;
        for (int dk = 0; dk < 64; ++dk) a += qi[t * 64 + dk] * ki[s * 64 + dk];
        att[tid] = (s <= t) ? a : 0.f; }
    __syncthreads();
    { const int t = tid >> 7, dv = tid & 127; float o = 0.f;
#pragma unroll 8
      for (int dk = 0; dk < 64; ++dk) o += qi[t * 64 + dk] * S0[dk * 128 + dv];
#pragma unroll
      for (int s = 0; s < 4; ++s) o += att[t * 4 + s] * vv[s * 128 + dv];
      const float ss = wave_sum(o * o); if (F.lane == 0) red[F.wave] = ss;
      __syncthreads();
      const float tot = red[2 * t] + red[2 * t + 1]; const float rstd = 1.0f / sqrtf(tot * (1.0f / 128.0f) + 1e-6f);
      const float gn = ((const float*)A.in[19])[h * 128 + dv]; const float rr = bf2f(Z[(size_t)(row0 + t) * ZE + 1024 + h * 128 + dv]);
      OP[(size_t)(row0 + t) * DM + h * 128 + dv] = (bf16)f2bf(o * rstd * gn * siluf_(rr)); }
#pragma unroll
    for (int j = 0; j < 4; ++j) { const int e = 4 * (tid + 512 * j), dk = e >> 7, dv = e & 127; const float dec = __expf(bc[3 * 64 + dk]);
        f32x4 sn = *(const LAS f32x4*)(S0 + e) * dec;
#pragma unroll
        for (int s = 0; s < 4; ++s) sn += kk[s * 64 + dk] * *(const LAS f32x4*)(vv + s * 128 + dv);
        *(f32x4*)(Sout + e) = sn; }
    __syncthreads();
}
__device__ __forceinline__ void pool_prompt_unit(Frame& F, int unit) {
    const bf16* Z = WS_PTR(bf16, WS_Z); bf16* OP = WS_PTR(bf16, WS_OP); float* hp = F.out + O_POOLP;
    int c = threadIdx.x; asm volatile("" : "+v"(c));
    const int b = unit >> 7, t0 = (unit & 127) * 64, w = 2 << (c >> 7); const size_t rb = (size_t)b * TP;
    float s = 0.f;
    { float pv[16];
#pragma unroll
      for (int j = 0; j < 16; ++j) { const int t = t0 - 1 - j; pv[j] = (j < w && t >= 0) ? bf2f(Z[(rb + t) * ZE + 1536 + c]) : 0.f; }
#pragma unroll
      for (int j = 0; j < 16; ++j) s += pv[j]; }
#pragma unroll 1
    for (int tb = t0; tb < t0 + 64; tb += 16) { float uv[16], ov[16];
#pragma unroll
        for (int j = 0; j < 16; ++j) { const int t = tb + j; uv[j] = bf2f(Z[(rb + t) * ZE + 1536 + c]); ov[j] = (t - w >= 0) ? bf2f(Z[(rb + t - w) * ZE + 1536 + c]) : 0.f; }
#pragma unroll
        for (int j = 0; j < 16; ++j) { const int t = tb + j; s += uv[j]; s -= ov[j];
            const float cnt = (float)((t + 1 < w) ? t + 1 : w);
            OP[(rb + t) * DM + 512 + c] = (bf16)f2bf(s / cnt - uv[j]);
            if (t >= TP - 15) hp[((size_t)b * 15 + (t - (TP - 15))) * 512 + c] = uv[j]; } }
}
__device__ __forceinline__ void pool_sample_unit(Frame& F, const Args& A, int b) {
    const bf16* Z = WS_PTR(bf16, WS_Z); bf16* OP = WS_PTR(bf16, WS_OP); float* hs = F.out + O_POOLS + (size_t)b * 15 * 512; const float* hin = (const float*)A.in[3] + (size_t)b * 15 * 512;
    int c = threadIdx.x; asm volatile("" : "+v"(c));
    const int w = 2 << (c >> 7); float full[19];
#pragma unroll
    for (int i = 0; i < 15; ++i) full[i] = hin[i * 512 + c];
#pragma unroll
    for (int t = 0; t < 4; ++t) full[15 + t] = bf2f(Z[(size_t)(MP + 4 * b + t) * ZE + 1536 + c]);
#pragma unroll
    for (int t = 0; t < 4; ++t) { float s = 0.f;
#pragma unroll
        for (int j = 0; j < 16; ++j) if (j < w) s += full[15 + t - j];
        OP[(size_t)(MP + 4 * b + t) * DM + 512 + c] = (bf16)f2bf(s / (float)w - full[15 + t]); }
#pragma unroll
    for (int i = 0; i < 15; ++i) hs[i * 512 + c] = full[4 + i];
}
__device__ __forceinline__ void even_mid_phase(Frame& F, const Args& A) {
    constexpr int N1 = 1024, N2 = 512, N3 = 256, N4 = 128;
    for (int u = F.bx; u < N1 + N2 + N3 + N4; u += F.G) {
        if (u < N1) gla_g1_unit(F, A, u);
        else if (u < N1 + N2) gla_sample_unit(F, A, u - N1);
        else if (u < N1 + N2 + N3) pool_prompt_unit(F, u - N1 - N2);
        else pool_sample_unit(F, A, u - N1 - N2 - N3);
    }
}
__device__ __forceinline__ void odd_rows(Frame& F, const Args& A) {
    const bf16* Z = WS_PTR(bf16, WS_Z); bf16* CQN = WS_PTR(bf16, WS_CQN); bf16* CKVB = WS_PTR(bf16, WS_CKVB); bf16* KRB = WS_PTR(bf16, WS_KRB); const float* rt = WS_PTR(float, WS_RT);
    const float* q_norm = (const float*)A.in[24]; const float* kv_norm = (const float*)A.in[26];
    const int gw = F.bx * NWAVES + F.wave, NGW = F.G * NWAVES, lane = F.lane;
    for (int row = gw; row < MT; row += NGW) {
        const bf16* zr = Z + (size_t)row * ZO;
        { float v[6]; float ss = 0.f;
#pragma unroll
          for (int j = 0; j < 3; ++j) { const unsigned w = *(const unsigned*)(zr + 2 * lane + 128 * j); v[2 * j] = bf2f((unsigned short)(w & 0xffffu)); v[2 * j + 1] = bf2f((unsigned short)(w >> 16)); ss += v[2 * j] * v[2 * j] + v[2 * j + 1] * v[2 * j + 1]; }
          const float rstd = 1.0f / sqrtf(wave_sum(ss) * (1.0f / 384.0f) + 1e-6f);
#pragma unroll
          for (int j = 0; j < 3; ++j) { const int c = 2 * lane + 128 * j; *(GAS unsigned*)(CQN + (size_t)row * 384 + c) = pk2(v[2 * j] * rstd * q_norm[c], v[2 * j + 1] * rstd * q_norm[c + 1]); } }
        { const v2u w = *(const v2u*)(zr + 384 + 4 * lane); f32x4 v = {bf2f((unsigned short)(w.x & 0xffffu)), bf2f((unsigned short)(w.x >> 16)), bf2f((unsigned short)(w.y & 0xffffu)), bf2f((unsigned short)(w.y >> 16))};
          const float ss = wave_sum((v[0] * v[0] + v[1] * v[1]) + (v[2] * v[2] + v[3] * v[3])); const float rstd = 1.0f / sqrtf(ss * (1.0f / 256.0f) + 1e-6f);
          const f32x4 o = (v * rstd) * *(const f32x4*)(kv_norm + 4 * lane);
          *(f32x4*)(F.out + O_CKV + (size_t)row * 256 + 4 * lane) = o;
          v2u ob; ob.x = pk2(o[0], o[1]); ob.y = pk2(o[2], o[3]); *(GAS v2u*)(CKVB + (size_t)row * 256 + 4 * lane) = ob; }
        if (lane < 16) { const float x1 = bf2f(zr[640 + lane]), x2 = bf2f(zr[640 + 16 + lane]); const f32x2 cs = *(const f32x2*)(rt + (size_t)posof(row) * 32 + 2 * lane);
          const float o1 = x1 * cs[0] - x2 * cs[1], o2 = x2 * cs[0] + x1 * cs[1];
          F.out[O_KR + (size_t)row * 32 + lane] = o1; F.out[O_KR + (size_t)row * 32 + 16 + lane] = o2;
          KRB[(size_t)row * 32 + lane] = (bf16)f2bf(o1); KRB[(size_t)row * 32 + 16 + lane] = (bf16)f2bf(o2); }
    }
}
template <bool SAMPLE> __device__ __forceinline__ void conv_unit(Frame& F, const Args& A, int unit) {
    constexpr int NTOK = SAMPLE ? 4 : 32, NR = NTOK + 30;
    const bf16* Z = WS_PTR(bf16, WS_Z); bf16* OP = WS_PTR(bf16, WS_OP);
    const float* conv_w = (const float*)A.in[29]; const float* conv_b = (const float*)A.in[30]; const float* ng = (const float*)A.in[31]; const float* nb = (const float*)A.in[32];
    int c = threadIdx.x; asm volatile("" : "+v"(c)); const int lane = c & 63, wave = __builtin_amdgcn_readfirstlane(c >> 6);
    LAS float* cvl = (LAS float*)F.lds;
    LAS float* stat = cvl + 32 * 512;
    const int b = SAMPLE ? unit : (unit >> 8), t0 = SAMPLE ? 0 : (unit & 255) * 32; const size_t rb = SAMPLE ? (size_t)(MP + 4 * b) : (size_t)b * TP;
    float u[NR];
    { bf16 av[NR], gv[NR];
#pragma unroll
      for (int rr = 0; rr < NR; ++rr) { const int t = t0 - 30 + rr; av[rr] = 0; gv[rr] = 0; u[rr] = 0.f;
          if (t >= 0) { const bf16* zr = Z + (rb + t) * ZO; av[rr] = zr[672 + c]; gv[rr] = zr[1184 + c]; }
          else if (SAMPLE) u[rr] = ((const float*)A.in[6])[((size_t)b * 30 + rr) * 512 + c]; }
#pragma unroll
      for (int rr = 0; rr < NR; ++rr) { const int t = t0 - 30 + rr; if (t >= 0) u[rr] = bf2f(av[rr]) * sigmoidf_(bf2f(gv[rr])); } }
    if (SAMPLE) { float* cs = F.out + O_CONVS + (size_t)b * 30 * 512;
#pragma unroll
        for (int i = 0; i < 30; ++i) cs[i * 512 + c] = u[4 + i]; }
    else if (t0 == TP - 32) { float* cp = F.out + O_CONVP + (size_t)b * 30 * 512;
#pragma unroll
        for (int i = 0; i < 30; ++i) cp[i * 512 + c] = u[32 + i]; }
    float cv[NTOK];
    { const float bias = conv_b[c];
#pragma unroll
      for (int tt = 0; tt < NTOK; ++tt) cv[tt] = bias;
#pragma unroll
      for (int j = 0; j < 31; ++j) { const float w = conv_w[j * 512 + c];
#pragma unroll
          for (int tt = 0; tt < NTOK; ++tt) cv[tt] += w * u[tt + j]; } }
#pragma unroll
    for (int tt = 0; tt < NTOK; ++tt) cvl[tt * 512 + c] = cv[tt];
    __syncthreads();
    for (int tt = wave; tt < NTOK; tt += NWAVES) { float s1 = 0.f, s2 = 0.f;
#pragma unroll
        for (int j = 0; j < 8; ++j) { const float x = cvl[tt * 512 + lane + 64 * j]; s1 += x; s2 += x * x; }
        s1 = wave_sum(s1); s2 = wave_sum(s2); const float mean = s1 * (1.0f / 512.0f); const float var = fmaxf(s2 * (1.0f / 512.0f) - mean * mean, 0.f);
        if (lane == 0) { stat[2 * tt] = mean; stat[2 * tt + 1] = 1.0f / sqrtf(var + 1e-6f); } }
    __syncthreads();
    const float gg = ng[c], bb = nb[c];
#pragma unroll
    for (int tt = 0; tt < NTOK; ++tt) { const float y = (cv[tt] - stat[2 * tt]) * stat[2 * tt + 1] * gg + bb;
        OP[(rb + t0 + tt) * DM + 512 + c] = (bf16)f2bf(siluf_(y)); }
    __syncthreads();
}
__device__ __forceinline__ void odd_thin_phase(Frame& F, const Args& A) {
    odd_rows(F, A);
    for (int u = F.bx; u < 512 + 128; u += F.G) { if (u < 512) conv_unit<false>(F, A, u); else conv_unit<true>(F, A, u - 512); }
}
typedef short v4i16_t __attribute__((ext_vector_type(4)));
__device__ __forceinline__ s16x4 vtr(const LAS unsigned char* p) { return __builtin_bit_cast(s16x4, __builtin_amdgcn_ds_read_tr16_b64_v4i16((LAS v4i16_t*)p)); }
#define LBAR() asm volatile("s_waitcnt lgkmcnt(0)\n\ts_barrier" ::: "memory")
__device__ __forceinline__ float xhalf_max(float v) { auto rr = __builtin_amdgcn_permlane32_swap(__float_as_uint(v), __float_as_uint(v), false, false); return fmaxf(__uint_as_float(rr[0]), __uint_as_float(rr[1])); }
__device__ __forceinline__ float xhalf_sum(float v) { auto rr = __builtin_amdgcn_permlane32_swap(__float_as_uint(v), __float_as_uint(v), false, false); return __uint_as_float(rr[0]) + __uint_as_float(rr[1]); }
__device__ __forceinline__ int crow(int r, int hi) { return (r & 3) + 8 * (r >> 2) + 4 * hi; }
__device__ __forceinline__ bf16x8 pack8(const f32x16& p, int s8) {
    v4u w; w.x = pg8::cvt_pk_bf16(p[s8 + 0], p[s8 + 1]); w.y = pg8::cvt_pk_bf16(p[s8 + 2], p[s8 + 3]); w.z = pg8::cvt_pk_bf16(p[s8 + 4], p[s8 + 5]); w.w = pg8::cvt_pk_bf16(p[s8 + 6], p[s8 + 7]);
    return __builtin_bit_cast(bf16x8, w);
}
constexpr int PA_KROW = 208, PA_VROW = 144, PA_VOFF = 64 * PA_KROW, PA_BUF = PA_VOFF + 64 * PA_VROW;
__device__ __forceinline__ void pattn_unit(Frame& F, int b, int h, int qb) {
    const bf16* Q = WS_PTR(bf16, WS_Q); const bf16* KV = WS_PTR(bf16, WS_KV); const bf16* KRB = WS_PTR(bf16, WS_KRB); bf16* OP = WS_PTR(bf16, WS_OP);
    int tid = threadIdx.x; asm volatile("" : "+v"(tid));
    const int lane = tid & 63, wid = __builtin_amdgcn_readfirstlane(tid >> 6), r32 = lane & 31, hi = lane >> 5;
    const size_t rb = (size_t)b * TP; const int q0w = 256 * qb + 32 * wid, NT = 4 * (qb + 1);
    LAS unsigned char* L = F.lds;
    const int skey = tid >> 3, sc = tid & 7, rkey = tid >> 2, rc = tid & 3;
    const bf16* gk = KV + (rb + skey) * 1024 + h * 64 + 8 * sc; const bf16* gv = gk + 512; const bf16* gr = KRB + (rb + rkey) * 32 + 8 * rc;
    const int lk = skey * PA_KROW + (sc << 4), lv = PA_VOFF + skey * PA_VROW + (sc << 4), lr = rkey * PA_KROW + ((8 + rc) << 4);
    v4u sk, sv, sr = {0u, 0u, 0u, 0u};
#define PA_LOAD(kt) do { sk = *(const v4u*)(gk + (size_t)(kt) * 64 * 1024); sv = *(const v4u*)(gv + (size_t)(kt) * 64 * 1024); if (tid < 256) sr = *(const v4u*)(gr + (size_t)(kt) * 64 * 32); } while (0)
#define PA_STORE(bufo) do { *(LAS v4u*)(L + (bufo) + lk) = sk; *(LAS v4u*)(L + (bufo) + lv) = sv; if (tid < 256) *(LAS v4u*)(L + (bufo) + lr) = sr; } while (0)
    PA_LOAD(0);
    bf16x8 qf[6];
    { const bf16* qp = Q + (rb + q0w + r32) * 768 + h * 96 + 8 * hi;
#pragma unroll
      for (int kk = 0; kk < 6; ++kk) qf[kk] = *(const bf16x8*)(qp + 16 * kk); }
    f32x16 o0 = {}, o1 = {}; float mrun = -1e30f, lrun = 0.f;
    PA_STORE(0);
    LBAR();
    const int aoffk = r32 * PA_KROW + (hi << 4);
    const int g = lane >> 4, i16 = lane & 15, hg = g >> 1;
    const int voff = PA_VOFF + (4 * hg + (i16 >> 2)) * PA_VROW + ((16 * (g & 1) + 4 * (i16 & 3)) << 1);
    for (int kt = 0; kt < NT; ++kt) {
        const int bufo = (kt & 1) * PA_BUF;
        if (kt + 1 < NT) PA_LOAD(kt + 1);
        if (64 * kt <= q0w + 31) {
            f32x16 p0 = {}, p1 = {};
            { bf16x8 ka[12];
#pragma unroll
              for (int kk = 0; kk < 6; ++kk) { ka[2 * kk] = *(const LAS bf16x8*)(L + bufo + aoffk + 32 * kk); ka[2 * kk + 1] = *(const LAS bf16x8*)(L + bufo + aoffk + 32 * PA_KROW + 32 * kk); }
#pragma unroll
              for (int kk = 0; kk < 6; ++kk) { p0 = __builtin_amdgcn_mfma_f32_32x32x16_bf16(ka[2 * kk], qf[kk], p0, 0, 0, 0); p1 = __builtin_amdgcn_mfma_f32_32x32x16_bf16(ka[2 * kk + 1], qf[kk], p1, 0, 0, 0); } }
            s16x4 vlo[8], vhi[8];
#pragma unroll
            for (int hf = 0; hf < 2; ++hf)
#pragma unroll
                for (int s = 0; s < 2; ++s)
#pragma unroll
                    for (int dt = 0; dt < 2; ++dt) { const int a0 = bufo + voff + (32 * hf + 16 * s) * PA_VROW + 64 * dt; vlo[(hf * 2 + s) * 2 + dt] = vtr(L + a0); vhi[(hf * 2 + s) * 2 + dt] = vtr(L + a0 + 8 * PA_VROW); }
            if (64 * kt + 63 > q0w) { const int qq = q0w + r32;
#pragma unroll
                for (int r = 0; r < 16; ++r) { const int key = 64 * kt + crow(r, hi); if (key > qq) p0[r] = -INFINITY; if (key + 32 > qq) p1[r] = -INFINITY; } }
            float mt = fmaxf(p0[0], p1[0]);
#pragma unroll
            for (int r = 1; r < 16; ++r) mt = fmaxf(mt, fmaxf(p0[r], p1[r]));
            mt = xhalf_max(mt);
            const float mnew = fmaxf(mrun, mt), alpha = __builtin_amdgcn_exp2f(mrun - mnew); mrun = mnew;
            float rs = 0.f;
#pragma unroll
            for (int r = 0; r < 16; ++r) { p0[r] = __builtin_amdgcn_exp2f(p0[r] - mnew); p1[r] = __builtin_amdgcn_exp2f(p1[r] - mnew); rs += p0[r] + p1[r]; }
            rs = xhalf_sum(rs); lrun = lrun * alpha + rs;
#pragma unroll
            for (int r = 0; r < 16; ++r) { o0[r] *= alpha; o1[r] *= alpha; }
#pragma unroll
            for (int hf = 0; hf < 2; ++hf)
#pragma unroll
                for (int s = 0; s < 2; ++s) { const bf16x8 pb = pack8(hf ? p1 : p0, 8 * s);
#pragma unroll
                    for (int dt = 0; dt < 2; ++dt) { const s16x4 lo = vlo[(hf * 2 + s) * 2 + dt], hh = vhi[(hf * 2 + s) * 2 + dt];
                        const bf16x8 va = {lo[0], lo[1], lo[2], lo[3], hh[0], hh[1], hh[2], hh[3]};
                        if (dt == 0) o0 = __builtin_amdgcn_mfma_f32_32x32x16_bf16(va, pb, o0, 0, 0, 0); else o1 = __builtin_amdgcn_mfma_f32_32x32x16_bf16(va, pb, o1, 0, 0, 0); } }
        }
        if (kt + 1 < NT) PA_STORE(((kt + 1) & 1) * PA_BUF);
        LBAR();
    }
#undef PA_LOAD
#undef PA_STORE
    const float rl = 1.0f / lrun;
    bf16* op = OP + (rb + q0w + r32) * DM + h * 64;
#pragma unroll
    for (int dt = 0; dt < 2; ++dt)
#pragma unroll
        for (int rq = 0; rq < 4; ++rq) { const f32x16& o = dt ? o1 : o0; v2u w; w.x = pk2(o[4 * rq] * rl, o[4 * rq + 1] * rl); w.y = pk2(o[4 * rq + 2] * rl, o[4 * rq + 3] * rl);
            *(GAS v2u*)(op + 32 * dt + 8 * rq + 4 * hi) = w; }
}

constexpr int DT_ROW = 592, DT_TILE = 64 * DT_ROW, DT_QOFF = 2 * DT_TILE, DT_QN = DT_QOFF + 32 * DT_ROW, DT_ML = 133120;
__device__ __forceinline__ void dattn_unit(Frame& F, const Args& A, int unit) {
    const bf16* Q = WS_PTR(bf16, WS_Q); float* PART = WS_PTR(float, WS_PART) + (size_t)unit * PART_F; float* QD = WS_PTR(float, WS_QD);
    const float* cckv = (const float*)A.in[4]; const float* ckr = (const float*)A.in[5]; const int* ptab = (const int*)A.in[7]; const float* w_uk = (const float*)A.in[27];
    int tid = threadIdx.x; asm volatile("" : "+v"(tid));
    const int lane = tid & 63, wid = __builtin_amdgcn_readfirstlane(tid >> 6), r32 = lane & 31, hi = lane >> 5, b = unit >> 3, sp = unit & 7;
    LAS unsigned char* L = F.lds; LAS float* qn = (LAS float*)(L + DT_QN); LAS float* ml = (LAS float*)(L + DT_ML);
    const f32x4* dummy = (const f32x4*)WS_PTR(float, WS_DUMMY);
    LAS int* pidl = (LAS int*)(L + DT_ML + 2048);
    if (tid < 8) pidl[tid] = ptab[b * 64 + sp * 8 + tid];
    __syncthreads();
    f32x4 st0[9], st1[9];
    const int wofs = (tid >> 6) * DT_ROW + (tid & 63) * 8, wofr = (tid >> 3) * DT_ROW + 512 + (tid & 7) * 8;
#define DT_LOAD(tl, st) do { const int t_ = (tl); const bool real_ = t_ < 16; const int pid = pidl[real_ ? (t_ >> 1) : 0]; \
        const f32x4* pc = real_ ? (const f32x4*)(cckv + ((size_t)pid * 128 + (t_ & 1) * 64) * 256) : dummy; const f32x4* pr = real_ ? (const f32x4*)(ckr + ((size_t)pid * 128 + (t_ & 1) * 64) * 32) : dummy; \
        _Pragma("unroll") for (int i = 0; i < 8; ++i) st[i] = __builtin_nontemporal_load(pc + tid + 512 * i); \
        st[8] = __builtin_nontemporal_load(pr + tid); } while (0)
#define DT_STORE(bufo, st) do { _Pragma("unroll") for (int i = 0; i < 8; ++i) { v2u w_; w_.x = pg8::cvt_pk_bf16(st[i][0], st[i][1]); w_.y = pg8::cvt_pk_bf16(st[i][2], st[i][3]); *(LAS v2u*)(L + (bufo) + wofs + i * 8 * DT_ROW) = w_; } \
        { v2u w_; w_.x = pg8::cvt_pk_bf16(st[8][0], st[8][1]); w_.y = pg8::cvt_pk_bf16(st[8][2], st[8][3]); *(LAS v2u*)(L + (bufo) + wofr) = w_; } } while (0)
    DT_LOAD(0, st0); DT_LOAD(1, st1);
    { const int t = tid >> 7, c6 = (tid & 127) * 6;
      const bf16* qp = Q + (size_t)(MP + 4 * b + t) * 768 + c6;
#pragma unroll
      for (int e = 0; e < 6; ++e) { const int c = c6 + e, hh = c / 96, d = c % 96; const bf16 v = qp[e];
          if (d < 64) qn[(t * 8 + hh) * 64 + d] = bf2f(v);
          else { const int q = t * 8 + hh, col = 256 + (d - 64); *(LAS bf16*)(L + DT_QOFF + q * DT_ROW + col * 2) = v;
                 if (sp == 0) QD[((size_t)b * 32 + q) * 288 + col] = bf2f(v); } } }
    __syncthreads();
    { const int hh = tid >> 6, rr = tid & 63;
#pragma unroll 1
      for (int j = 0; j < 4; ++j) { const int r = rr + 64 * j; const f32x4* wp = (const f32x4*)(w_uk + ((size_t)r * 8 + hh) * 64); float a0 = 0.f, a1 = 0.f, a2 = 0.f, a3 = 0.f;
#pragma unroll 4
          for (int d4 = 0; d4 < 16; ++d4) { const f32x4 w = wp[d4];
              const f32x4 x0 = *(const LAS f32x4*)(qn + (0 * 8 + hh) * 64 + 4 * d4), x1 = *(const LAS f32x4*)(qn + (1 * 8 + hh) * 64 + 4 * d4), x2 = *(const LAS f32x4*)(qn + (2 * 8 + hh) * 64 + 4 * d4), x3 = *(const LAS f32x4*)(qn + (3 * 8 + hh) * 64 + 4 * d4);
              a0 += (w[0] * x0[0] + w[1] * x0[1]) + (w[2] * x0[2] + w[3] * x0[3]); a1 += (w[0] * x1[0] + w[1] * x1[1]) + (w[2] * x1[2] + w[3] * x1[3]);
              a2 += (w[0] * x2[0] + w[1] * x2[1]) + (w[2] * x2[2] + w[3] * x2[3]); a3 += (w[0] * x3[0] + w[1] * x3[1]) + (w[2] * x3[2] + w[3] * x3[3]); }
          const float av[4] = {a0, a1, a2, a3};
#pragma unroll
          for (int t = 0; t < 4; ++t) { const int q = t * 8 + hh; *(LAS bf16*)(L + DT_QOFF + q * DT_ROW + r * 2) = (bf16)f2bf(av[t]);
              if (sp == 0) QD[((size_t)b * 32 + q) * 288 + r] = av[t]; } } }
    DT_STORE(0, st0);
    LBAR();
    DT_LOAD(2, st0);
    bf16x8 qf[18];
#pragma unroll
    for (int kk = 0; kk < 18; ++kk) qf[kk] = *(const LAS bf16x8*)(L + DT_QOFF + (lane & 31) * DT_ROW + ((lane >> 5) << 4) + 32 * kk);
    const int kh = wid & 1, dq = wid >> 1, g = lane >> 4, i16 = lane & 15, hg = g >> 1;
    f32x16 o0 = {}, o1 = {}; float mrun = -1e30f, lrun = 0.f;
    const int arow = (32 * kh + r32) * DT_ROW + (hi << 4);
    const int voff = (32 * kh + 4 * hg + (i16 >> 2)) * DT_ROW + ((64 * dq + 16 * (g & 1) + 4 * (i16 & 3)) << 1);
#define DT_ITER(tl, bufo, bufn, stn, DOSTORE, DOLOAD) do { \
        f32x16 p = {}; \
_Pragma("unroll") \
        for (int g6 = 0; g6 < 3; ++g6) { bf16x8 ka[6]; \
_Pragma("unroll") \
            for (int j = 0; j < 6; ++j) ka[j] = *(const LAS bf16x8*)(L + bufo + arow + 32 * (6 * g6 + j)); \
_Pragma("unroll") \
            for (int j = 0; j < 6; ++j) p = __builtin_amdgcn_mfma_f32_32x32x16_bf16(ka[j], qf[6 * g6 + j], p, 0, 0, 0); } \
        s16x4 vlo[4], vhi[4]; \
_Pragma("unroll") \
        for (int s = 0; s < 2; ++s) \
_Pragma("unroll") \
            for (int dt = 0; dt < 2; ++dt) { const int a0 = bufo + voff + 16 * s * DT_ROW + 64 * dt; vlo[2 * s + dt] = vtr(L + a0); vhi[2 * s + dt] = vtr(L + a0 + 8 * DT_ROW); } \
        float mt = p[0]; \
_Pragma("unroll") \
        for (int r = 1; r < 16; ++r) mt = fmaxf(mt, p[r]); \
        mt = xhalf_max(mt); \
        const float mnew = fmaxf(mrun, mt), alpha = __builtin_amdgcn_exp2f(mrun - mnew); mrun = mnew; \
        float rs = 0.f; \
_Pragma("unroll") \
        for (int r = 0; r < 16; ++r) { p[r] = __builtin_amdgcn_exp2f(p[r] - mnew); rs += p[r]; } \
        rs = xhalf_sum(rs); lrun = lrun * alpha + rs; \
_Pragma("unroll") \
        for (int r = 0; r < 16; ++r) { o0[r] *= alpha; o1[r] *= alpha; } \
_Pragma("unroll") \
        for (int s = 0; s < 2; ++s) { const bf16x8 pb = pack8(p, 8 * s); \
_Pragma("unroll") \
            for (int dt = 0; dt < 2; ++dt) { const s16x4 lo = vlo[2 * s + dt], hh = vhi[2 * s + dt]; \
                const bf16x8 va = {lo[0], lo[1], lo[2], lo[3], hh[0], hh[1], hh[2], hh[3]}; \
                if (dt == 0) o0 = __builtin_amdgcn_mfma_f32_32x32x16_bf16(va, pb, o0, 0, 0, 0); else o1 = __builtin_amdgcn_mfma_f32_32x32x16_bf16(va, pb, o1, 0, 0, 0); } } \
        if (DOSTORE) DT_STORE(bufn, stn); \
        LBAR(); \
        if (DOLOAD) DT_LOAD((tl) + 3, stn); } while (0)
    for (int tl = 0; tl < 16; tl += 2) { DT_ITER(tl, 0, DT_TILE, st1, (tl) + 1 < 16, true); DT_ITER(tl + 1, DT_TILE, 0, st0, (tl) + 2 < 16, true); }
#undef DT_ITER
#undef DT_LOAD
#undef DT_STORE
    { LAS float* ow = (LAS float*)L + (size_t)wid * 2048;
#pragma unroll
      for (int dt = 0; dt < 2; ++dt)
#pragma unroll
          for (int r = 0; r < 16; ++r) ow[(32 * dt + crow(r, hi)) * 32 + r32] = dt ? o1[r] : o0[r];
      if (hi == 0) { ml[wid * 64 + r32] = mrun; ml[wid * 64 + 32 + r32] = lrun; } }
    __syncthreads();
    { const int q = tid & 31, dvg = tid >> 5, dqq = dvg >> 2;
      const float m0 = ml[(2 * dqq) * 64 + q], m1 = ml[(2 * dqq + 1) * 64 + q], ms = fmaxf(m0, m1);
      const float w0 = __builtin_amdgcn_exp2f(m0 - ms), w1 = __builtin_amdgcn_exp2f(m1 - ms);
      const float ls = w0 * ml[(2 * dqq) * 64 + 32 + q] + w1 * ml[(2 * dqq + 1) * 64 + 32 + q];
#pragma unroll
      for (int j = 0; j < 16; ++j) { const int dv = dvg * 16 + j, dvl = dv & 63;
          PART[dv * 32 + q] = w0 * ((LAS float*)L)[(size_t)(2 * dqq) * 2048 + dvl * 32 + q] + w1 * ((LAS float*)L)[(size_t)(2 * dqq + 1) * 2048 + dvl * 32 + q]; }
      if (dvg == 0) { PART[8192 + q] = ms; PART[8192 + 32 + q] = ls; } }
    __syncthreads();
}
__device__ __forceinline__ void dcombine_unit(Frame& F, const Args& A, int b) {
    const float* PART = WS_PTR(float, WS_PART) + (size_t)b * NSPLIT * PART_F; const float* QD = WS_PTR(float, WS_QD) + (size_t)b * 32 * 288; bf16* OP = WS_PTR(bf16, WS_OP);
    const float* ckv = F.out + O_CKV + (size_t)(MP + 4 * b) * 256; const float* kr = F.out + O_KR + (size_t)(MP + 4 * b) * 32; const float* w_uv = (const float*)A.in[28];
    int tid = threadIdx.x; asm volatile("" : "+v"(tid));
    LAS float* lat = (LAS float*)F.lds; LAS float* sn = lat + 8192; LAS float* ck = sn + 128; LAS float* qd = ck + 1152;
    for (int i = tid; i < 1024; i += 512) ck[(i >> 8) * 288 + (i & 255)] = ckv[i];
    if (tid < 128) ck[(tid >> 5) * 288 + 256 + (tid & 31)] = kr[tid];
    for (int i = tid; i < 32 * 288; i += 512) qd[(i / 288) * 289 + (i % 288)] = QD[i];
    __syncthreads();
    { const int q = tid >> 4, part = tid & 15; float a[4] = {0.f, 0.f, 0.f, 0.f};
#pragma unroll
      for (int i = 0; i < 18; ++i) { const int r = part * 18 + i; const float x = qd[q * 289 + r];
#pragma unroll
          for (int s = 0; s < 4; ++s) a[s] += x * ck[s * 288 + r]; }
#pragma unroll
      for (int s = 0; s < 4; ++s) { float v = a[s]; v += __shfl_xor(v, 1); v += __shfl_xor(v, 2); v += __shfl_xor(v, 4); v += __shfl_xor(v, 8); a[s] = v; }
      if (part < 4) sn[q * 4 + part] = (part <= (q >> 3)) ? a[part] : -INFINITY; }
    __syncthreads();
    { const int q = tid & 31, dvg = tid >> 5; float mk[NSPLIT], ms = -1e30f;
#pragma unroll
      for (int s = 0; s < NSPLIT; ++s) { mk[s] = PART[(size_t)s * PART_F + 8192 + q]; ms = fmaxf(ms, mk[s]); }
      float pn[4];
#pragma unroll
      for (int s = 0; s < 4; ++s) { pn[s] = sn[q * 4 + s]; ms = fmaxf(ms, pn[s]); }
      float wg[NSPLIT], ls = 0.f;
#pragma unroll
      for (int s = 0; s < NSPLIT; ++s) { wg[s] = __builtin_amdgcn_exp2f(mk[s] - ms); ls += wg[s] * PART[(size_t)s * PART_F + 8192 + 32 + q]; }
#pragma unroll
      for (int s = 0; s < 4; ++s) { pn[s] = __builtin_amdgcn_exp2f(pn[s] - ms); ls += pn[s]; }
      const float rl = 1.0f / ls;
#pragma unroll 1
      for (int j0 = 0; j0 < 16; j0 += 4) { float pv[4][NSPLIT];
#pragma unroll
          for (int j = 0; j < 4; ++j)
#pragma unroll
              for (int s = 0; s < NSPLIT; ++s) pv[j][s] = PART[(size_t)s * PART_F + (dvg * 16 + j0 + j) * 32 + q];
#pragma unroll
          for (int j = 0; j < 4; ++j) { const int dv = dvg * 16 + j0 + j; float acc = 0.f;
#pragma unroll
              for (int s = 0; s < NSPLIT; ++s) acc += wg[s] * pv[j][s];
#pragma unroll
              for (int s = 0; s < 4; ++s) acc += pn[s] * ck[s * 288 + dv];
              lat[q * 256 + dv] = acc * rl; } } }
    __syncthreads();
    { const int hh = tid >> 6, v = tid & 63; float a[4] = {0.f, 0.f, 0.f, 0.f};
#pragma unroll 1
      for (int r0 = 0; r0 < 256; r0 += 32) { float w[32];
#pragma unroll
          for (int i = 0; i < 32; ++i) w[i] = w_uv[((size_t)(r0 + i) * 8 + hh) * 64 + v];
#pragma unroll
          for (int i = 0; i < 32; ++i)
#pragma unroll
              for (int t = 0; t < 4; ++t) a[t] += w[i] * lat[(t * 8 + hh) * 256 + r0 + i]; }
#pragma unroll
      for (int t = 0; t < 4; ++t) OP[(size_t)(MP + 4 * b + t) * DM + hh * 64 + v] = (bf16)f2bf(a[t]); }
    __syncthreads();
}
__device__ __forceinline__ void attn_phase(Frame& F, const Args& A) {
    const bool dfirst = ((F.bx >> 3) & 1) != 0;
#pragma unroll 1
    for (int part = 0; part < 2; ++part) {
#ifndef ATT_NO_D
        if ((part == 0) == dfirst) { for (int rd = 0; rd < NREP(17); ++rd) for (int du = F.bx; du < 128 * NSPLIT; du += F.G) dattn_unit(F, A, du); }
        else
#endif
#ifndef ATT_NO_P
        { for (int rp = 0; rp < NREP(18); ++rp) for (int pr2 = 2 * F.bx; pr2 < 512; pr2 += 2 * F.G) {
#pragma unroll 1
                   for (int e = 0; e < 2; ++e) { const int pr = pr2 >> 1, bh = pr >> 4, s = pr & 15; pattn_unit(F, bh >> 3, bh & 7, e ? s : 31 - s); } } }
#else
        {}
#endif
    }
}
constexpr int N_PHASE_IDS = 43;
#ifndef PHMASK
#define PHMASK 0xFFFFFFFFu
#endif
#define EN(n) (((PHMASK) >> (n)) & 1u)
#define REPSEAM(n) do { if (rep_ + 1 < NREP(n) && args.use_bar) xcd_barrier(bar); } while (0)
#ifndef MK_ONE_LAUNCH
#define MK_ONE_LAUNCH 1
#endif
__global__ void __launch_bounds__(NWAVES * 64, 2) mk_fwd(Args args) {
    extern __shared__ __attribute__((aligned(16))) unsigned char lds[];
    Frame F;
    F.lds = (LAS unsigned char*)lds; F.MISC = (volatile LAS unsigned*)(F.lds + MISC_OFF);
    F.tid = threadIdx.x; F.lane = F.tid & 63; F.wave = __builtin_amdgcn_readfirstlane(F.tid >> 6); F.G = gridDim.x; F.bx = blockIdx.x;
    F.ws = args.ws; F.out = args.out; F.ctl = (gu32*)(args.ws + WS_CTL);
    for (int u = F.tid; u < (LDS_BYTES - LDSCTL_OFF) / 4; u += NWAVES * 64) ((LAS unsigned*)(F.lds + LDSCTL_OFF))[u] = 0u;
    __syncthreads();
    XcdBarrier bar; bar.bar = (unsigned*)(F.ctl + CW_BAR); bar.x = 0; bar.st = nullptr;
    if (args.use_bar) bar = xcd_barrier_post((unsigned*)(F.ctl + CW_BAR), F.MISC + 8);
    const int lo = args.ph_lo, hi = args.ph_hi;
#define RUN(k) (lo <= (k) && (k) < hi)
#define FRESH() do { int t_ = threadIdx.x; asm volatile("" : "+v"(t_)); F.tid = t_; F.lane = t_ & 63; F.wave = __builtin_amdgcn_readfirstlane(t_ >> 6); } while (0)
#define SEAM(k) do { if (args.use_bar && (k) + 1 < hi) xcd_barrier(bar); } while (0)
    LAS unsigned char* ring = F.lds;
    const float* xin_p = (const float*)args.in[0]; const float* xin_s = (const float*)args.in[1] - (size_t)MP * DM;
    float* X = WS_PTR(float, WS_X); bf16* H = WS_PTR(bf16, WS_H); bf16* ACT = WS_PTR(bf16, WS_ACT); bf16* Z = WS_PTR(bf16, WS_Z); bf16* OP = WS_PTR(bf16, WS_OP); float* MOD = WS_PTR(float, WS_MOD);
    const float* norm_g = (const float*)args.in[12];

    if (EN(0) && RUN(0)) { for (int rep_ = 0; rep_ < NREP(0); ++rep_) { FRESH(); p0_prologue(F, args); REPSEAM(0); } SEAM(0); }
    if (EN(1) && RUN(1)) { for (int rep_ = 0; rep_ < NREP(1); ++rep_) { pg8::Gemm g{WS_PTR(bf16, WS_SC), WS_PTR(bf16, WS_ADAT), 256, MODLD, DM, DM, DM}; pg8::StaticOrder S; S.init(256, MODLD, F.G, F.bx);
        pg8::EpiMod E{MOD, (const float*)args.in[11]};
        pg8::gemm_phase<pg8::EpiMod, pg8::StaticOrder, true, true>(ring, g, S, E); REPSEAM(1); } SEAM(1); }
    for (int i = 0; i < 4; ++i) {
        const int pb = 2 + 10 * i, l = i >> 1, f = i & 1;
        const float* src_p = (i == 0) ? xin_p : X; const float* src_s = (i == 0) ? xin_s : X;
        const float* modl = MOD + l * 9216;
        if (EN(2) && RUN(pb + 0)) { for (int rep_ = 0; rep_ < NREP(2); ++rep_) { FRESH(); nm_phase(F, src_p, src_s, norm_g + (l * 3 + (f ? 2 : 0)) * DM, modl + (f ? 6 : 0) * DM, H, X, WS_PTR(float, WS_SLAB), (i == 0 || rep_ > 0) ? 0 : (f ? 4 : 11), (f ? MOD + (l) * 9216 + 5 * DM : MOD + (l - 1) * 9216 + 8 * DM), f ? 1.0f : 0.5f); REPSEAM(2); } SEAM(pb + 0); }
        if (EN(3) && RUN(pb + 1)) { for (int rep_ = 0; rep_ < NREP(3); ++rep_) { pg8::Gemm g{H, WS_PTR(bf16, WS_W13T + (size_t)i * W13T_STRIDE), MT, 2 * FF, DM, DM, DM}; pg8::StaticOrder S; S.init(MT, 2 * FF, F.G, F.bx);
            pg8::EpiSwiglu E{ACT, FF};
            pg8::gemm_phase<pg8::EpiSwiglu, pg8::StaticOrder, true, true>(ring, g, S, E); REPSEAM(3); } SEAM(pb + 1); }
        if (EN(4) && RUN(pb + 2)) { for (int rep_ = 0; rep_ < NREP(4); ++rep_) {
            { pg8::Gemm g{ACT, WS_PTR(bf16, WS_W2T + (size_t)i * W2T_STRIDE), MP, DM, FF, FF, FF}; pg8::StaticOrder S; S.init(MP, DM, F.G, F.bx);
              pg8::EpiRes E{src_p, src_s, rep_ ? WS_PTR(float, WS_DUMMY) : X, modl + (f ? 8 : 2) * DM, 0.5f};
              pg8::gemm_phase<pg8::EpiRes, pg8::StaticOrder, true, true>(ring, g, S, E); }
            __syncthreads();
            { pg8::Gemm g{ACT, WS_PTR(bf16, WS_W2T + (size_t)i * W2T_STRIDE), MT, DM, args.k_kv, FF, FF}; pg8::SplitKOrder S{MP / 256, 2, 4, 11, 256, F.G, F.bx};
              pg8::EpiPartial E{WS_PTR(float, WS_SLAB)};
              pg8::gemm_phase<pg8::EpiPartial, pg8::SplitKOrder, true, true>(ring, g, S, E); }
            REPSEAM(4); } SEAM(pb + 2); }
        if (f == 0) {
            if (EN(5) && RUN(pb + 3)) { for (int rep_ = 0; rep_ < NREP(2); ++rep_) { FRESH(); nm_phase(F, X, X, norm_g + (l * 3 + 1) * DM, modl + 3 * DM, H, X, WS_PTR(float, WS_SLAB), rep_ ? 0 : 11, modl + 2 * DM, 0.5f); REPSEAM(2); } SEAM(pb + 3); }
            if (EN(6) && RUN(pb + 4)) { for (int rep_ = 0; rep_ < NREP(6); ++rep_) { const int NZ = l ? ZO : ZE; pg8::Gemm g{H, WS_PTR(bf16, l ? WS_ODIN : WS_EVIN), MT, NZ, DM, DM, DM}; pg8::StaticOrder S; S.init(MT, NZ, F.G, F.bx);
                pg8::EpiPlain E{Z, NZ};
                pg8::gemm_phase<pg8::EpiPlain, pg8::StaticOrder, true, true>(ring, g, S, E); REPSEAM(6); } SEAM(pb + 4); }
            if (RUN(pb + 5)) { if (l == 0) { if (EN(7)) for (int rep_ = 0; rep_ < NREP(7); ++rep_) { FRESH(); even_mid_phase(F, args); REPSEAM(7); } } else { if (EN(8)) for (int rep_ = 0; rep_ < NREP(8); ++rep_) { FRESH(); odd_thin_phase(F, args); REPSEAM(8); } } SEAM(pb + 5); }
            if (RUN(pb + 6)) { FRESH();
                if (l == 0) { if (EN(9)) gla_g2_phase(F); }
                else { for (int rep_ = 0; rep_ < NREP(10); ++rep_) { if (EN(10)) { pg8::Gemm g{WS_PTR(bf16, WS_CQN), WS_PTR(bf16, WS_WUQ), MT, 768, args.k_q, args.k_q, args.k_q}; pg8::StaticOrder S; S.init(MT, 768, F.G, F.bx);
                         pg8::EpiQ E{WS_PTR(bf16, WS_Q), WS_PTR(float, WS_RT)};
                         pg8::gemm_phase<pg8::EpiQ, pg8::StaticOrder, true, true>(ring, g, S, E); }
                       __syncthreads();
                       if (EN(16)) { const int nkv = opaque_int(1024), mkv = opaque_int(MP); pg8::Gemm g{WS_PTR(bf16, WS_CKVB), WS_PTR(bf16, WS_WKV), mkv, nkv, args.k_kv, args.k_kv, args.k_kv}; pg8::StaticOrder S; S.init(mkv, nkv, F.G, F.bx);
                         pg8::EpiPlain E{WS_PTR(bf16, WS_KV), nkv};
                         pg8::gemm_phase<pg8::EpiPlain, pg8::StaticOrder, true, true>(ring, g, S, E); } REPSEAM(10); } }
                SEAM(pb + 6); }
            if (RUN(pb + 7)) { if (l == 0) { if (EN(11)) for (int rep_ = 0; rep_ < NREP(11); ++rep_) { FRESH(); for (int u = F.bx; u < 1024; u += F.G) gla_g3_unit(F, args, u); REPSEAM(11); } } else { if (EN(12)) for (int rep_ = 0; rep_ < NREP(12); ++rep_) { FRESH(); attn_phase(F, args); REPSEAM(12); } } SEAM(pb + 7); }
            if (RUN(pb + 8)) { FRESH(); if (l == 1) { if (EN(13)) for (int rep_ = 0; rep_ < NREP(13); ++rep_) { for (int b = F.bx; b < 128; b += F.G) dcombine_unit(F, args, b); REPSEAM(13); } SEAM(pb + 8); } }
            if (EN(14) && RUN(pb + 9)) { for (int rep_ = 0; rep_ < NREP(14); ++rep_) {
                { pg8::Gemm g{OP, WS_PTR(bf16, l ? WS_ODOUT : WS_EVOUT), MP, DM, DM, DM, DM}; pg8::StaticOrder S; S.init(MP, DM, F.G, F.bx);
                  pg8::EpiRes E{X, X, rep_ ? WS_PTR(float, WS_DUMMY) : X, modl + 5 * DM, 1.0f};
                  pg8::gemm_phase<pg8::EpiRes, pg8::StaticOrder, true, true>(ring, g, S, E); }
                __syncthreads();
                { pg8::Gemm g{OP, WS_PTR(bf16, l ? WS_ODOUT : WS_EVOUT), MT, DM, args.k_kv, DM, DM}; pg8::SplitKOrder S{MP / 256, 2, 4, 4, 256, F.G, F.bx};
                  pg8::EpiPartial E{WS_PTR(float, WS_SLAB)};
                  pg8::gemm_phase<pg8::EpiPartial, pg8::SplitKOrder, true, true>(ring, g, S, E); }
                REPSEAM(14); } SEAM(pb + 9); }
        }
    }
    if (EN(15) && RUN(42)) { for (int rep_ = 0; rep_ < NREP(15); ++rep_) { FRESH(); final_phase(F, X, (const float*)args.in[34], F.out + O_Y, WS_PTR(float, WS_SLAB), 11, MOD + 9216 + 8 * DM, 0.5f); REPSEAM(15); } }
#undef RUN
#undef SEAM
}

extern "C" void kernel_launch(void* const* d_in, const int* in_sizes, int n_in, void* d_out, int out_size, void* d_ws, size_t ws_size, hipStream_t stream) {
    static int grid = 0;
    if (grid == 0) {
        if (n_in != 35 || (size_t)out_size != O_END || ws_size < WS_END) { fprintf(stderr, "kernel_launch: unexpected shapes: n_in %d out %d ws %zu\n", n_in, out_size, ws_size); grid = -1; return; }
        int dev = 0, cus = 0, per_cu = 0;
        if (hipGetDevice(&dev) != hipSuccess || hipDeviceGetAttribute(&cus, hipDeviceAttributeMultiprocessorCount, dev) != hipSuccess) { grid = -1; return; }
        if (hipFuncSetAttribute((const void*)mk_fwd, hipFuncAttributeMaxDynamicSharedMemorySize, LDS_BYTES) != hipSuccess) { fprintf(stderr, "kernel_launch: hipFuncSetAttribute failed\n"); grid = -1; return; }
        if (hipOccupancyMaxActiveBlocksPerMultiprocessor(&per_cu, (const void*)mk_fwd, NWAVES * 64, LDS_BYTES) != hipSuccess || per_cu < 1) fprintf(stderr, "kernel_launch: occupancy query says %d\n", per_cu);
        (void)hipGetLastError();
        grid = cus;
    }
    if (grid < 0) return;
    if (hipMemsetAsync((char*)d_ws + WS_CTL, 0, CTL_ZERO_BYTES, stream) != hipSuccess) return;
    Args a{};
    for (int i = 0; i < 35; ++i) a.in[i] = d_in[i];
    a.out = (float*)d_out; a.ws = (unsigned char*)d_ws; a.k_q = 384; a.k_kv = 256; a.pad = 0;
#if MK_ONE_LAUNCH
    a.ph_lo = 0; a.ph_hi = N_PHASE_IDS; a.use_bar = 1;
    hipLaunchKernelGGL(mk_fwd, dim3(grid), dim3(NWAVES * 64), LDS_BYTES, stream, a);
#else
    for (int id = 0; id < N_PHASE_IDS; ++id) {
        if (id >= 2 && id < 42) { const int i = (id - 2) / 10, k = (id - 2) % 10; if (k >= 3 && (i & 1)) continue; if (k == 8 && i == 0) continue; }
        a.ph_lo = id; a.ph_hi = id + 1; a.use_bar = 0;
        hipLaunchKernelGGL(mk_fwd, dim3(grid), dim3(NWAVES * 64), LDS_BYTES, stream, a);
    }
#endif
}
```

Baseline: 2.609 ms.

## Move GLA chunk math to bf16 MFMA and reuse cumulative decay across phases

The GLA per-chunk state (k^T v) and output (q·S plus masked intra-chunk attention times V) move from scalar fp32 LDS loops to bf16 MFMA 32x32x16 with transposed LDS reads. The cumulative decay computed in g1 is written to a new workspace buffer so g3 reads it back instead of recomputing it. Alongside this, the MLA decode split count drops from 8 to 4, the g2 scan unrolls 16 instead of 8, and the workspace pointers are re-derived in each phase. The intent is to cut ALU and LDS time in the GLA phases, at the cost of bf16 rounding of the intermediates and extra global traffic for the decay buffer.

```diff
diff --git a/kernel.hip b/kernel.hip
--- a/kernel.hip
+++ b/kernel.hip
@@ -285,8 +285,8 @@
 constexpr size_t WS_ADAT = 83 * MiB, WS_SC = 119 * MiB, WS_RT = 120 * MiB, WS_MOD = 122 * MiB;
 constexpr size_t WS_X = 140 * MiB, WS_H = 206 * MiB, WS_ACT = 239 * MiB, WS_Z = 330 * MiB, WS_OP = 405 * MiB;
 constexpr size_t WS_US = 438 * MiB, WS_DS = 470 * MiB, WS_CQN = 471 * MiB, WS_CKVB = 484 * MiB, WS_KRB = 493 * MiB, WS_Q = 495 * MiB, WS_KV = 520 * MiB;
-constexpr size_t WS_PART = 552 * MiB, WS_QD = 586 * MiB, WS_SLAB = 592 * MiB, WS_DUMMY = 616 * MiB, WS_END = 682 * MiB;
-constexpr int NSPLIT = 8, PART_F = 32 * 256 + 64;
+constexpr size_t WS_PART = 552 * MiB, WS_QD = 586 * MiB, WS_SLAB = 592 * MiB, WS_DUMMY = 616 * MiB, WS_BCS = 682 * MiB, WS_END = 698 * MiB;
+constexpr int NSPLIT = 4, PART_F = 32 * 256 + 64;
 constexpr size_t O_Y = 0, O_GLAP = 17301504, O_GLAS = O_GLAP + 65536, O_POOLP = O_GLAS + 4194304, O_POOLS = O_POOLP + 15360, O_CKV = O_POOLS + 983040,
                  O_KR = O_CKV + 4325376, O_CONVP = O_KR + 540672, O_CONVS = O_CONVP + 30720, O_END = O_CONVS + 1966080;
 constexpr int CW_TMO = 0, CW_CODE = 1, CW_BAR = 4096;
@@ -312,6 +312,18 @@
 #endif
 __device__ __forceinline__ int opaque_int(int v) { asm volatile("" : "+s"(v)); return v; }
 #define NREP(n) ((((PROBE_DUP) >> (n)) & 1u) ? opaque_int(2) : 1)
+
+
+typedef short v4i16_t __attribute__((ext_vector_type(4)));
+__device__ __forceinline__ s16x4 vtr(const LAS unsigned char* p) { return __builtin_bit_cast(s16x4, __builtin_amdgcn_ds_read_tr16_b64_v4i16((LAS v4i16_t*)p)); }
+#define LBAR() asm volatile("s_waitcnt lgkmcnt(0)\n\ts_barrier" ::: "memory")
+__device__ __forceinline__ float xhalf_max(float v) { auto rr = __builtin_amdgcn_permlane32_swap(__float_as_uint(v), __float_as_uint(v), false, false); return fmaxf(__uint_as_float(rr[0]), __uint_as_float(rr[1])); }
+__device__ __forceinline__ float xhalf_sum(float v) { auto rr = __builtin_amdgcn_permlane32_swap(__float_as_uint(v), __float_as_uint(v), false, false); return __uint_as_float(rr[0]) + __uint_as_float(rr[1]); }
+__device__ __forceinline__ int crow(int r, int hi) { return (r & 3) + 8 * (r >> 2) + 4 * hi; }
+__device__ __forceinline__ bf16x8 pack8(const f32x16& p, int s8) {
+    v4u w; w.x = pg8::cvt_pk_bf16(p[s8 + 0], p[s8 + 1]); w.y = pg8::cvt_pk_bf16(p[s8 + 2], p[s8 + 3]); w.z = pg8::cvt_pk_bf16(p[s8 + 4], p[s8 + 5]); w.w = pg8::cvt_pk_bf16(p[s8 + 6], p[s8 + 7]);
+    return __builtin_bit_cast(bf16x8, w);
+}
 
 #define XB_TMO      128
 #define XB_XCNT(j)  (256  + 64 * (j))
@@ -553,9 +565,9 @@
     }
 }
 __device__ __forceinline__ float logsig16(float x) { return (fminf(x, 0.f) - __logf(1.0f + __expf(-fabsf(x)))) * (1.0f / 16.0f); }
-__device__ __forceinline__ void gla_cumdecay(Frame& F, const bf16* Z, int row0, int h, const float* gate_w2, const float* gate_b, LAS float* bcs, LAS float* gl, LAS float* seg) {
+__device__ __forceinline__ void gla_cumdecay(Frame& F, unsigned glw, int h, const float* gate_w2, const float* gate_b, LAS float* bcs, LAS float* gl, LAS float* seg) {
     const int tid = F.tid;
-    { const int t = tid >> 3, j2 = (tid & 7) * 2; const unsigned w = *(const unsigned*)(Z + (size_t)(row0 + t) * ZE + 2048 + j2);
+    { const int t = tid >> 3, j2 = (tid & 7) * 2; const unsigned w = glw;
       gl[t * 16 + j2] = bf2f((unsigned short)(w & 0xffffu)); gl[t * 16 + j2 + 1] = bf2f((unsigned short)(w >> 16)); }
     __syncthreads();
     { const int t = tid >> 3, dk8 = (tid & 7) * 8; float x[8];
@@ -580,31 +592,38 @@
       for (int i = 0; i < 8; ++i) bcs[(sg * 8 + i) * 64 + dk] += pre; }
     __syncthreads();
 }
+constexpr int GK_ROW = 144, GV_ROW = 272;
 __device__ __forceinline__ void gla_g1_unit(Frame& F, const Args& A, int unit) {
     const bf16* Z = WS_PTR(bf16, WS_Z); float* US = WS_PTR(float, WS_US); float* DS = WS_PTR(float, WS_DS);
     int tid = threadIdx.x; asm volatile("" : "+v"(tid)); F.tid = tid; F.lane = tid & 63; F.wave = __builtin_amdgcn_readfirstlane(tid >> 6);
     const int bh = unit >> 7, n = unit & 127, b = bh >> 2, h = bh & 3, row0 = b * TP + n * 64;
-    LAS float* bcs = (LAS float*)F.lds; LAS float* kk = bcs + 4096; LAS float* vv = kk + 4096; LAS float* gl = vv + 8192; LAS float* seg = gl + 1024;
-    gla_cumdecay(F, Z, row0, h, (const float*)A.in[17], (const float*)A.in[18], bcs, gl, seg);
-    { const int s = tid >> 3, dk8 = (tid & 7) * 8; const v4u kw = *(const v4u*)(Z + (size_t)(row0 + s) * ZE + 256 + h * 64 + dk8);
-#pragma unroll
-      for (int e = 0; e < 4; ++e) { const unsigned w = kw[e]; const int d0 = dk8 + 2 * e;
-          kk[s * 64 + d0] = bf2f((unsigned short)(w & 0xffffu)) * __expf(bcs[63 * 64 + d0] - bcs[s * 64 + d0]);
-          kk[s * 64 + d0 + 1] = bf2f((unsigned short)(w >> 16)) * __expf(bcs[63 * 64 + d0 + 1] - bcs[s * 64 + d0 + 1]); }
-      const int dv16 = (tid & 7) * 16;
-#pragma unroll
-      for (int q = 0; q < 2; ++q) { const v4u vw = *(const v4u*)(Z + (size_t)(row0 + s) * ZE + 512 + h * 128 + dv16 + 8 * q);
-#pragma unroll
-          for (int e = 0; e < 4; ++e) { vv[s * 128 + dv16 + 8 * q + 2 * e] = bf2f((unsigned short)(vw[e] & 0xffffu)); vv[s * 128 + dv16 + 8 * q + 2 * e + 1] = bf2f((unsigned short)(vw[e] >> 16)); } }
+    LAS float* bcs = (LAS float*)F.lds; LAS float* gl = bcs + 4096; LAS float* seg = gl + 1024;
+    LAS unsigned char* KK = F.lds + 24576; LAS unsigned char* VV = KK + 64 * GK_ROW;
+    const int s = tid >> 3, dk8 = (tid & 7) * 8, dv16 = (tid & 7) * 16;
+    const bf16* zr = Z + (size_t)(row0 + s) * ZE;
+    const unsigned glw = *(const unsigned*)(zr + 2048 + (tid & 7) * 2); const v4u kw = *(const v4u*)(zr + 256 + h * 64 + dk8); const v4u vw0 = *(const v4u*)(zr + 512 + h * 128 + dv16), vw1 = *(const v4u*)(zr + 512 + h * 128 + dv16 + 8);
+    gla_cumdecay(F, glw, h, (const float*)A.in[17], (const float*)A.in[18], bcs, gl, seg);
+    { v4u o; f32x4 bq0, bq1;
+#pragma unroll
+      for (int e = 0; e < 4; ++e) { const unsigned w = kw[e]; const int d0 = dk8 + 2 * e; const float c0 = bcs[s * 64 + d0], c1 = bcs[s * 64 + d0 + 1];
+          if (e < 2) { bq0[2 * e] = c0; bq0[2 * e + 1] = c1; } else { bq1[2 * e - 4] = c0; bq1[2 * e - 3] = c1; }
+          o[e] = pk2(bf2f((unsigned short)(w & 0xffffu)) * __expf(bcs[63 * 64 + d0] - c0), bf2f((unsigned short)(w >> 16)) * __expf(bcs[63 * 64 + d0 + 1] - c1)); }
+      *(LAS v4u*)(KK + s * GK_ROW + dk8 * 2) = o;
+      float* bg = WS_PTR(float, WS_BCS) + (size_t)unit * 4096 + s * 64 + dk8; *(f32x4*)bg = bq0; *(f32x4*)(bg + 4) = bq1;
+      *(LAS v4u*)(VV + s * GV_ROW + dv16 * 2) = vw0; *(LAS v4u*)(VV + s * GV_ROW + (dv16 + 8) * 2) = vw1;
       if (tid < 64) DS[(size_t)unit * 64 + tid] = __expf(bcs[63 * 64 + tid]); }
     __syncthreads();
-    { const int dkq = tid >> 5, dvq = tid & 31; f32x4 acc[4] = {{0.f, 0.f, 0.f, 0.f}, {0.f, 0.f, 0.f, 0.f}, {0.f, 0.f, 0.f, 0.f}, {0.f, 0.f, 0.f, 0.f}};
-#pragma unroll 4
-      for (int s = 0; s < 64; ++s) { const f32x4 a = *(const LAS f32x4*)(kk + s * 64 + 4 * dkq), bv = *(const LAS f32x4*)(vv + s * 128 + 4 * dvq);
-#pragma unroll
-          for (int i = 0; i < 4; ++i) acc[i] += a[i] * bv; }
-#pragma unroll
-      for (int i = 0; i < 4; ++i) *(f32x4*)(US + ((size_t)unit * 64 + 4 * dkq + i) * 128 + 4 * dvq) = acc[i]; }
+    { const int lane = F.lane, wid = F.wave, r32 = lane & 31, hi = lane >> 5, g = lane >> 4, i16 = lane & 15, hg = g >> 1, dkt = wid & 1, dvt = wid >> 1;
+      const int ka = (8 * hg + (i16 >> 2)) * GK_ROW + ((32 * dkt + 16 * (g & 1) + 4 * (i16 & 3)) << 1);
+      const int va = (8 * hg + (i16 >> 2)) * GV_ROW + ((32 * dvt + 16 * (g & 1) + 4 * (i16 & 3)) << 1);
+      f32x16 acc = {};
+#pragma unroll
+      for (int kk = 0; kk < 4; ++kk) { const s16x4 a0 = vtr(KK + ka + 16 * kk * GK_ROW), a1 = vtr(KK + ka + (16 * kk + 4) * GK_ROW), b0 = vtr(VV + va + 16 * kk * GV_ROW), b1 = vtr(VV + va + (16 * kk + 4) * GV_ROW);
+          const bf16x8 af = {a0[0], a0[1], a0[2], a0[3], a1[0], a1[1], a1[2], a1[3]}, bfr = {b0[0], b0[1], b0[2], b0[3], b1[0], b1[1], b1[2], b1[3]};
+          acc = __builtin_amdgcn_mfma_f32_32x32x16_bf16(af, bfr, acc, 0, 0, 0); }
+      float* up = US + (size_t)unit * 8192 + 32 * dvt + r32;
+#pragma unroll
+      for (int r = 0; r < 16; ++r) up[(32 * dkt + crow(r, hi)) * 128] = acc[r]; }
     __syncthreads();
 }
 __device__ __forceinline__ void gla_g2_phase(Frame& F) {
@@ -612,11 +631,11 @@
     for (int gid = F.bx * 512 + F.tid; gid < 8 * 8192; gid += F.G * 512) {
         const int bh = gid >> 13, e = gid & 8191, dk = e >> 7;
         float* up = US + (size_t)bh * 128 * 8192 + e; const float* dp = DS + (size_t)bh * 128 * 64 + dk; float S = 0.f;
-        for (int n0 = 0; n0 < 128; n0 += 8) { float uu[8], dd[8];
-#pragma unroll
-            for (int i = 0; i < 8; ++i) { uu[i] = up[(size_t)(n0 + i) * 8192]; dd[i] = dp[(n0 + i) * 64]; }
-#pragma unroll
-            for (int i = 0; i < 8; ++i) { up[(size_t)(n0 + i) * 8192] = S; S = dd[i] * S + uu[i]; } }
+        for (int n0 = 0; n0 < 128; n0 += 16) { float uu[16], dd[16];
+#pragma unroll
+            for (int i = 0; i < 16; ++i) { uu[i] = up[(size_t)(n0 + i) * 8192]; dd[i] = dp[(n0 + i) * 64]; }
+#pragma unroll
+            for (int i = 0; i < 16; ++i) { up[(size_t)(n0 + i) * 8192] = S; S = dd[i] * S + uu[i]; } }
         outp[gid] = S;
     }
 }
@@ -624,48 +643,60 @@
     const bf16* Z = WS_PTR(bf16, WS_Z); const float* US = WS_PTR(float, WS_US); bf16* OP = WS_PTR(bf16, WS_OP);
     int tid = threadIdx.x; asm volatile("" : "+v"(tid)); F.tid = tid; F.lane = tid & 63; F.wave = __builtin_amdgcn_readfirstlane(tid >> 6);
     const int bh = unit >> 7, n = unit & 127, b = bh >> 2, h = bh & 3, row0 = b * TP + n * 64;
-    LAS float* bcs = (LAS float*)F.lds; LAS float* attT = bcs;
-    LAS float* qiT = bcs + 4096; LAS float* kiT = qiT + 4096; LAS float* vv = kiT + 4096; LAS float* Sst = vv + 8192; LAS float* gl = Sst + 8192; LAS float* seg = gl + 1024;
-    gla_cumdecay(F, Z, row0, h, (const float*)A.in[17], (const float*)A.in[18], bcs, gl, seg);
-    { const int t = tid >> 3, dk8 = (tid & 7) * 8;
-      const v4u qw = *(const v4u*)(Z + (size_t)(row0 + t) * ZE + h * 64 + dk8), kw = *(const v4u*)(Z + (size_t)(row0 + t) * ZE + 256 + h * 64 + dk8);
-#pragma unroll
-      for (int e = 0; e < 4; ++e) { const int d0 = dk8 + 2 * e; const float b0 = bcs[t * 64 + d0], b1 = bcs[t * 64 + d0 + 1];
-          qiT[d0 * 64 + t] = 0.125f * bf2f((unsigned short)(qw[e] & 0xffffu)) * __expf(b0); qiT[(d0 + 1) * 64 + t] = 0.125f * bf2f((unsigned short)(qw[e] >> 16)) * __expf(b1);
-          kiT[d0 * 64 + t] = bf2f((unsigned short)(kw[e] & 0xffffu)) * __expf(-b0); kiT[(d0 + 1) * 64 + t] = bf2f((unsigned short)(kw[e] >> 16)) * __expf(-b1); }
-      const int dv16 = (tid & 7) * 16;
-#pragma unroll
-      for (int q = 0; q < 2; ++q) { const v4u vw = *(const v4u*)(Z + (size_t)(row0 + t) * ZE + 512 + h * 128 + dv16 + 8 * q);
-#pragma unroll
-          for (int e = 0; e < 4; ++e) { vv[t * 128 + dv16 + 8 * q + 2 * e] = bf2f((unsigned short)(vw[e] & 0xffffu)); vv[t * 128 + dv16 + 8 * q + 2 * e + 1] = bf2f((unsigned short)(vw[e] >> 16)); } }
-#pragma unroll
-      for (int j = 0; j < 4; ++j) *(LAS f32x4*)(Sst + 4 * (tid + 512 * j)) = *(const f32x4*)(US + (size_t)unit * 8192 + 4 * (tid + 512 * j)); }
-    __syncthreads();
-    { const int t4 = tid >> 5, s2 = tid & 31; f32x4 a0 = {0.f, 0.f, 0.f, 0.f}, a1 = {0.f, 0.f, 0.f, 0.f};
-#pragma unroll 4
-      for (int dk = 0; dk < 64; ++dk) { const f32x4 qv = *(const LAS f32x4*)(qiT + dk * 64 + 4 * t4); const f32x2 kv = *(const LAS f32x2*)(kiT + dk * 64 + 2 * s2);
-          a0 += qv * kv[0]; a1 += qv * kv[1]; }
-#pragma unroll
-      for (int i = 0; i < 4; ++i) { if (2 * s2 > 4 * t4 + i) a0[i] = 0.f; if (2 * s2 + 1 > 4 * t4 + i) a1[i] = 0.f; }
-      *(LAS f32x4*)(attT + (2 * s2) * 64 + 4 * t4) = a0; *(LAS f32x4*)(attT + (2 * s2 + 1) * 64 + 4 * t4) = a1; }
-    __syncthreads();
-    { const int t4 = tid >> 5, dvq = tid & 31; f32x4 o[4] = {{0.f, 0.f, 0.f, 0.f}, {0.f, 0.f, 0.f, 0.f}, {0.f, 0.f, 0.f, 0.f}, {0.f, 0.f, 0.f, 0.f}};
-#pragma unroll 4
-      for (int dk = 0; dk < 64; ++dk) { const f32x4 qv = *(const LAS f32x4*)(qiT + dk * 64 + 4 * t4), sv = *(const LAS f32x4*)(Sst + dk * 128 + 4 * dvq);
-#pragma unroll
-          for (int i = 0; i < 4; ++i) o[i] += qv[i] * sv; }
-      const int smax = 4 * t4 + 3;
-      for (int s = 0; s <= smax; ++s) { const f32x4 av = *(const LAS f32x4*)(attT + s * 64 + 4 * t4), v4 = *(const LAS f32x4*)(vv + s * 128 + 4 * dvq);
-#pragma unroll
-          for (int i = 0; i < 4; ++i) o[i] += av[i] * v4; }
-      const f32x4 gn = *(const f32x4*)((const float*)A.in[19] + h * 128 + 4 * dvq);
-#pragma unroll
-      for (int i = 0; i < 4; ++i) { const float ss = half_sum((o[i][0] * o[i][0] + o[i][1] * o[i][1]) + (o[i][2] * o[i][2] + o[i][3] * o[i][3]));
-          const float rstd = 1.0f / sqrtf(ss * (1.0f / 128.0f) + 1e-6f); const int row = row0 + 4 * t4 + i;
-          const v2u rw = *(const v2u*)(Z + (size_t)row * ZE + 1024 + h * 128 + 4 * dvq);
+    LAS float* red = (LAS float*)F.lds + 5632;
+    LAS unsigned char* QI = F.lds + 24576; LAS unsigned char* KI = QI + 64 * GK_ROW; LAS unsigned char* SS = KI + 64 * GK_ROW; LAS unsigned char* VV = SS + 64 * GV_ROW;
+    { const int t = tid >> 3, dk8 = (tid & 7) * 8, dv16 = (tid & 7) * 16; const bf16* zr = Z + (size_t)(row0 + t) * ZE;
+      const float* bg = WS_PTR(float, WS_BCS) + (size_t)unit * 4096 + t * 64 + dk8; const f32x4 bq0 = *(const f32x4*)bg, bq1 = *(const f32x4*)(bg + 4);
+      const v4u qw = *(const v4u*)(zr + h * 64 + dk8), kw = *(const v4u*)(zr + 256 + h * 64 + dk8), vw0 = *(const v4u*)(zr + 512 + h * 128 + dv16), vw1 = *(const v4u*)(zr + 512 + h * 128 + dv16 + 8);
+      f32x4 sv[4];
+#pragma unroll
+      for (int j = 0; j < 4; ++j) sv[j] = *(const f32x4*)(US + (size_t)unit * 8192 + 4 * (tid + 512 * j));
+      v4u qo, ko;
+#pragma unroll
+      for (int e = 0; e < 4; ++e) { const float b0 = e < 2 ? bq0[2 * e] : bq1[2 * e - 4], b1 = e < 2 ? bq0[2 * e + 1] : bq1[2 * e - 3];
+          qo[e] = pk2(0.125f * bf2f((unsigned short)(qw[e] & 0xffffu)) * __expf(b0), 0.125f * bf2f((unsigned short)(qw[e] >> 16)) * __expf(b1));
+          ko[e] = pk2(bf2f((unsigned short)(kw[e] & 0xffffu)) * __expf(-b0), bf2f((unsigned short)(kw[e] >> 16)) * __expf(-b1)); }
+      *(LAS v4u*)(QI + t * GK_ROW + dk8 * 2) = qo; *(LAS v4u*)(KI + t * GK_ROW + dk8 * 2) = ko;
+      *(LAS v4u*)(VV + t * GV_ROW + dv16 * 2) = vw0; *(LAS v4u*)(VV + t * GV_ROW + (dv16 + 8) * 2) = vw1;
+#pragma unroll
+      for (int j = 0; j < 4; ++j) { const int e4 = 4 * (tid + 512 * j), dk = e4 >> 7, dv = e4 & 127;
+          v2u so; so.x = pk2(sv[j][0], sv[j][1]); so.y = pk2(sv[j][2], sv[j][3]); *(LAS v2u*)(SS + dk * GV_ROW + dv * 2) = so; } }
+    __syncthreads();
+    const int lane = F.lane, wid = F.wave, r32 = lane & 31, hi = lane >> 5, g = lane >> 4, i16 = lane & 15, hg = g >> 1, dvt = wid & 3, tt = wid >> 2;
+    f32x16 o = {};
+    { bf16x8 qf[4];
+#pragma unroll
+      for (int kk = 0; kk < 4; ++kk) qf[kk] = *(const LAS bf16x8*)(QI + (32 * tt + r32) * GK_ROW + (hi << 4) + 32 * kk);
+      const int sa = (8 * hg + (i16 >> 2)) * GV_ROW + ((32 * dvt + 16 * (g & 1) + 4 * (i16 & 3)) << 1);
+#pragma unroll
+      for (int kk = 0; kk < 4; ++kk) { const s16x4 a0 = vtr(SS + sa + 16 * kk * GV_ROW), a1 = vtr(SS + sa + (16 * kk + 4) * GV_ROW);
+          const bf16x8 af = {a0[0], a0[1], a0[2], a0[3], a1[0], a1[1], a1[2], a1[3]};
+          o = __builtin_amdgcn_mfma_f32_32x32x16_bf16(af, qf[kk], o, 0, 0, 0); }
+      const int va = (4 * hg + (i16 >> 2)) * GV_ROW + ((32 * dvt + 16 * (g & 1) + 4 * (i16 & 3)) << 1);
+      for (int st = 0; st <= tt; ++st) { f32x16 at = {};
+#pragma unroll
+          for (int kk = 0; kk < 4; ++kk) { const bf16x8 kf = *(const LAS bf16x8*)(KI + (32 * st + r32) * GK_ROW + (hi << 4) + 32 * kk); at = __builtin_amdgcn_mfma_f32_32x32x16_bf16(kf, qf[kk], at, 0, 0, 0); }
+          if (st == tt) {
+#pragma unroll
+              for (int r = 0; r < 16; ++r) if (crow(r, hi) > r32) at[r] = 0.f; }
+#pragma unroll
+          for (int s2 = 0; s2 < 2; ++s2) { const bf16x8 pb = pack8(at, 8 * s2);
+              const s16x4 lo = vtr(VV + va + (32 * st + 16 * s2) * GV_ROW), hh = vtr(VV + va + (32 * st + 16 * s2 + 8) * GV_ROW);
+              const bf16x8 vf = {lo[0], lo[1], lo[2], lo[3], hh[0], hh[1], hh[2], hh[3]};
+              o = __builtin_amdgcn_mfma_f32_32x32x16_bf16(vf, pb, o, 0, 0, 0); } } }
+    { float ss = 0.f;
+#pragma unroll
+      for (int r = 0; r < 16; ++r) ss += o[r] * o[r];
+      ss = xhalf_sum(ss); if (hi == 0) red[dvt * 64 + 32 * tt + r32] = ss; }
+    __syncthreads();
+    { const int t = 32 * tt + r32; const float tot = (red[t] + red[64 + t]) + (red[128 + t] + red[192 + t]); const float rstd = 1.0f / sqrtf(tot * (1.0f / 128.0f) + 1e-6f);
+      const int row = row0 + t;
+#pragma unroll
+      for (int rq = 0; rq < 4; ++rq) { const int dv0 = 32 * dvt + 8 * rq + 4 * hi; const f32x4 gn = *(const f32x4*)((const float*)A.in[19] + h * 128 + dv0);
+          const v2u rw = *(const v2u*)(Z + (size_t)row * ZE + 1024 + h * 128 + dv0);
           const float r0 = bf2f((unsigned short)(rw.x & 0xffffu)), r1 = bf2f((unsigned short)(rw.x >> 16)), r2 = bf2f((unsigned short)(rw.y & 0xffffu)), r3 = bf2f((unsigned short)(rw.y >> 16));
-          v2u ow; ow.x = pk2(o[i][0] * rstd * gn[0] * siluf_(r0), o[i][1] * rstd * gn[1] * siluf_(r1)); ow.y = pk2(o[i][2] * rstd * gn[2] * siluf_(r2), o[i][3] * rstd * gn[3] * siluf_(r3));
-          *(GAS v2u*)(OP + (size_t)row * DM + h * 128 + 4 * dvq) = ow; } }
+          v2u ow; ow.x = pk2(o[4 * rq] * rstd * gn[0] * siluf_(r0), o[4 * rq + 1] * rstd * gn[1] * siluf_(r1)); ow.y = pk2(o[4 * rq + 2] * rstd * gn[2] * siluf_(r2), o[4 * rq + 3] * rstd * gn[3] * siluf_(r3));
+          *(GAS v2u*)(OP + (size_t)row * DM + h * 128 + dv0) = ow; } }
     __syncthreads();
 }
 __device__ __forceinline__ void gla_sample_unit(Frame& F, const Args& A, int unit) {
@@ -830,16 +861,6 @@
 __device__ __forceinline__ void odd_thin_phase(Frame& F, const Args& A) {
     odd_rows(F, A);
     for (int u = F.bx; u < 512 + 128; u += F.G) { if (u < 512) conv_unit<false>(F, A, u); else conv_unit<true>(F, A, u - 512); }
-}
-typedef short v4i16_t __attribute__((ext_vector_type(4)));
-__device__ __forceinline__ s16x4 vtr(const LAS unsigned char* p) { return __builtin_bit_cast(s16x4, __builtin_amdgcn_ds_read_tr16_b64_v4i16((LAS v4i16_t*)p)); }
-#define LBAR() asm volatile("s_waitcnt lgkmcnt(0)\n\ts_barrier" ::: "memory")
-__device__ __forceinline__ float xhalf_max(float v) { auto rr = __builtin_amdgcn_permlane32_swap(__float_as_uint(v), __float_as_uint(v), false, false); return fmaxf(__uint_as_float(rr[0]), __uint_as_float(rr[1])); }
-__device__ __forceinline__ float xhalf_sum(float v) { auto rr = __builtin_amdgcn_permlane32_swap(__float_as_uint(v), __float_as_uint(v), false, false); return __uint_as_float(rr[0]) + __uint_as_float(rr[1]); }
-__device__ __forceinline__ int crow(int r, int hi) { return (r & 3) + 8 * (r >> 2) + 4 * hi; }
-__device__ __forceinline__ bf16x8 pack8(const f32x16& p, int s8) {
-    v4u w; w.x = pg8::cvt_pk_bf16(p[s8 + 0], p[s8 + 1]); w.y = pg8::cvt_pk_bf16(p[s8 + 2], p[s8 + 3]); w.z = pg8::cvt_pk_bf16(p[s8 + 4], p[s8 + 5]); w.w = pg8::cvt_pk_bf16(p[s8 + 6], p[s8 + 7]);
-    return __builtin_bit_cast(bf16x8, w);
 }
 constexpr int PA_KROW = 208, PA_VROW = 144, PA_VOFF = 64 * PA_KROW, PA_BUF = PA_VOFF + 64 * PA_VROW;
 __device__ __forceinline__ void pattn_unit(Frame& F, int b, int h, int qb) {
@@ -924,15 +945,16 @@
     const bf16* Q = WS_PTR(bf16, WS_Q); float* PART = WS_PTR(float, WS_PART) + (size_t)unit * PART_F; float* QD = WS_PTR(float, WS_QD);
     const float* cckv = (const float*)A.in[4]; const float* ckr = (const float*)A.in[5]; const int* ptab = (const int*)A.in[7]; const float* w_uk = (const float*)A.in[27];
     int tid = threadIdx.x; asm volatile("" : "+v"(tid));
-    const int lane = tid & 63, wid = __builtin_amdgcn_readfirstlane(tid >> 6), r32 = lane & 31, hi = lane >> 5, b = unit >> 3, sp = unit & 7;
+    const int lane = tid & 63, wid = __builtin_amdgcn_readfirstlane(tid >> 6), r32 = lane & 31, hi = lane >> 5, b = unit / NSPLIT, sp = unit % NSPLIT;
     LAS unsigned char* L = F.lds; LAS float* qn = (LAS float*)(L + DT_QN); LAS float* ml = (LAS float*)(L + DT_ML);
     const f32x4* dummy = (const f32x4*)WS_PTR(float, WS_DUMMY);
     LAS int* pidl = (LAS int*)(L + DT_ML + 2048);
-    if (tid < 8) pidl[tid] = ptab[b * 64 + sp * 8 + tid];
+    constexpr int NPG = 64 / NSPLIT, NTL = 2 * NPG;
+    if (tid < NPG) pidl[tid] = ptab[b * 64 + sp * NPG + tid];
     __syncthreads();
     f32x4 st0[9], st1[9];
     const int wofs = (tid >> 6) * DT_ROW + (tid & 63) * 8, wofr = (tid >> 3) * DT_ROW + 512 + (tid & 7) * 8;
-#define DT_LOAD(tl, st) do { const int t_ = (tl); const bool real_ = t_ < 16; const int pid = pidl[real_ ? (t_ >> 1) : 0]; \
+#define DT_LOAD(tl, st) do { const int t_ = (tl); const bool real_ = t_ < NTL; const int pid = pidl[real_ ? (t_ >> 1) : 0]; \
         const f32x4* pc = real_ ? (const f32x4*)(cckv + ((size_t)pid * 128 + (t_ & 1) * 64) * 256) : dummy; const f32x4* pr = real_ ? (const f32x4*)(ckr + ((size_t)pid * 128 + (t_ & 1) * 64) * 32) : dummy; \
         _Pragma("unroll") for (int i = 0; i < 8; ++i) st[i] = __builtin_nontemporal_load(pc + tid + 512 * i); \
         st[8] = __builtin_nontemporal_load(pr + tid); } while (0)
@@ -1002,7 +1024,7 @@
         if (DOSTORE) DT_STORE(bufn, stn); \
         LBAR(); \
         if (DOLOAD) DT_LOAD((tl) + 3, stn); } while (0)
-    for (int tl = 0; tl < 16; tl += 2) { DT_ITER(tl, 0, DT_TILE, st1, (tl) + 1 < 16, true); DT_ITER(tl + 1, DT_TILE, 0, st0, (tl) + 2 < 16, true); }
+    for (int tl = 0; tl < NTL; tl += 2) { DT_ITER(tl, 0, DT_TILE, st1, (tl) + 1 < NTL, true); DT_ITER(tl + 1, DT_TILE, 0, st0, (tl) + 2 < NTL, true); }
 #undef DT_ITER
 #undef DT_LOAD
 #undef DT_STORE
@@ -1118,15 +1140,21 @@
     if (args.use_bar) bar = xcd_barrier_post((unsigned*)(F.ctl + CW_BAR), F.MISC + 8);
     const int lo = args.ph_lo, hi = args.ph_hi;
 #define RUN(k) (lo <= (k) && (k) < hi)
-#define FRESH() do { int t_ = threadIdx.x; asm volatile("" : "+v"(t_)); F.tid = t_; F.lane = t_ & 63; F.wave = __builtin_amdgcn_readfirstlane(t_ >> 6); } while (0)
+#define FRESH() do { int t_ = threadIdx.x; asm volatile("" : "+v"(t_)); F.tid = t_; F.lane = t_ & 63; F.wave = __builtin_amdgcn_readfirstlane(t_ >> 6); \
+    { unsigned char* w_ = args.ws; asm volatile("" : "+s"(w_)); F.ws = w_; float* o_ = args.out; asm volatile("" : "+s"(o_)); F.out = o_; } } while (0)
 #define SEAM(k) do { if (args.use_bar && (k) + 1 < hi) xcd_barrier(bar); } while (0)
     LAS unsigned char* ring = F.lds;
     const float* xin_p = (const float*)args.in[0]; const float* xin_s = (const float*)args.in[1] - (size_t)MP * DM;
-    float* X = WS_PTR(float, WS_X); bf16* H = WS_PTR(bf16, WS_H); bf16* ACT = WS_PTR(bf16, WS_ACT); bf16* Z = WS_PTR(bf16, WS_Z); bf16* OP = WS_PTR(bf16, WS_OP); float* MOD = WS_PTR(float, WS_MOD);
+#define X WS_PTR(float, WS_X)
+#define H WS_PTR(bf16, WS_H)
+#define ACT WS_PTR(bf16, WS_ACT)
+#define Z WS_PTR(bf16, WS_Z)
+#define OP WS_PTR(bf16, WS_OP)
+#define MOD WS_PTR(float, WS_MOD)
     const float* norm_g = (const float*)args.in[12];
 
     if (EN(0) && RUN(0)) { for (int rep_ = 0; rep_ < NREP(0); ++rep_) { FRESH(); p0_prologue(F, args); REPSEAM(0); } SEAM(0); }
-    if (EN(1) && RUN(1)) { for (int rep_ = 0; rep_ < NREP(1); ++rep_) { pg8::Gemm g{WS_PTR(bf16, WS_SC), WS_PTR(bf16, WS_ADAT), 256, MODLD, DM, DM, DM}; pg8::StaticOrder S; S.init(256, MODLD, F.G, F.bx);
+    if (EN(1) && RUN(1)) { for (int rep_ = 0; rep_ < NREP(1); ++rep_) { FRESH(); pg8::Gemm g{WS_PTR(bf16, WS_SC), WS_PTR(bf16, WS_ADAT), 256, MODLD, DM, DM, DM}; pg8::StaticOrder S; S.init(256, MODLD, F.G, F.bx);
         pg8::EpiMod E{MOD, (const float*)args.in[11]};
         pg8::gemm_phase<pg8::EpiMod, pg8::StaticOrder, true, true>(ring, g, S, E); REPSEAM(1); } SEAM(1); }
     for (int i = 0; i < 4; ++i) {
@@ -1134,10 +1162,10 @@
         const float* src_p = (i == 0) ? xin_p : X; const float* src_s = (i == 0) ? xin_s : X;
         const float* modl = MOD + l * 9216;
         if (EN(2) && RUN(pb + 0)) { for (int rep_ = 0; rep_ < NREP(2); ++rep_) { FRESH(); nm_phase(F, src_p, src_s, norm_g + (l * 3 + (f ? 2 : 0)) * DM, modl + (f ? 6 : 0) * DM, H, X, WS_PTR(float, WS_SLAB), (i == 0 || rep_ > 0) ? 0 : (f ? 4 : 11), (f ? MOD + (l) * 9216 + 5 * DM : MOD + (l - 1) * 9216 + 8 * DM), f ? 1.0f : 0.5f); REPSEAM(2); } SEAM(pb + 0); }
-        if (EN(3) && RUN(pb + 1)) { for (int rep_ = 0; rep_ < NREP(3); ++rep_) { pg8::Gemm g{H, WS_PTR(bf16, WS_W13T + (size_t)i * W13T_STRIDE), MT, 2 * FF, DM, DM, DM}; pg8::StaticOrder S; S.init(MT, 2 * FF, F.G, F.bx);
+        if (EN(3) && RUN(pb + 1)) { for (int rep_ = 0; rep_ < NREP(3); ++rep_) { FRESH(); pg8::Gemm g{H, WS_PTR(bf16, WS_W13T + (size_t)i * W13T_STRIDE), MT, 2 * FF, DM, DM, DM}; pg8::StaticOrder S; S.init(MT, 2 * FF, F.G, F.bx);
             pg8::EpiSwiglu E{ACT, FF};
             pg8::gemm_phase<pg8::EpiSwiglu, pg8::StaticOrder, true, true>(ring, g, S, E); REPSEAM(3); } SEAM(pb + 1); }
-        if (EN(4) && RUN(pb + 2)) { for (int rep_ = 0; rep_ < NREP(4); ++rep_) {
+        if (EN(4) && RUN(pb + 2)) { for (int rep_ = 0; rep_ < NREP(4); ++rep_) { FRESH();
             { pg8::Gemm g{ACT, WS_PTR(bf16, WS_W2T + (size_t)i * W2T_STRIDE), MP, DM, FF, FF, FF}; pg8::StaticOrder S; S.init(MP, DM, F.G, F.bx);
               pg8::EpiRes E{src_p, src_s, rep_ ? WS_PTR(float, WS_DUMMY) : X, modl + (f ? 8 : 2) * DM, 0.5f};
               pg8::gemm_phase<pg8::EpiRes, pg8::StaticOrder, true, true>(ring, g, S, E); }
@@ -1148,13 +1176,13 @@
             REPSEAM(4); } SEAM(pb + 2); }
         if (f == 0) {
             if (EN(5) && RUN(pb + 3)) { for (int rep_ = 0; rep_ < NREP(2); ++rep_) { FRESH(); nm_phase(F, X, X, norm_g + (l * 3 + 1) * DM, modl + 3 * DM, H, X, WS_PTR(float, WS_SLAB), rep_ ? 0 : 11, modl + 2 * DM, 0.5f); REPSEAM(2); } SEAM(pb + 3); }
-            if (EN(6) && RUN(pb + 4)) { for (int rep_ = 0; rep_ < NREP(6); ++rep_) { const int NZ = l ? ZO : ZE; pg8::Gemm g{H, WS_PTR(bf16, l ? WS_ODIN : WS_EVIN), MT, NZ, DM, DM, DM}; pg8::StaticOrder S; S.init(MT, NZ, F.G, F.bx);
+            if (EN(6) && RUN(pb + 4)) { for (int rep_ = 0; rep_ < NREP(6); ++rep_) { FRESH(); const int NZ = l ? ZO : ZE; pg8::Gemm g{H, WS_PTR(bf16, l ? WS_ODIN : WS_EVIN), MT, NZ, DM, DM, DM}; pg8::StaticOrder S; S.init(MT, NZ, F.G, F.bx);
                 pg8::EpiPlain E{Z, NZ};
                 pg8::gemm_phase<pg8::EpiPlain, pg8::StaticOrder, true, true>(ring, g, S, E); REPSEAM(6); } SEAM(pb + 4); }
             if (RUN(pb + 5)) { if (l == 0) { if (EN(7)) for (int rep_ = 0; rep_ < NREP(7); ++rep_) { FRESH(); even_mid_phase(F, args); REPSEAM(7); } } else { if (EN(8)) for (int rep_ = 0; rep_ < NREP(8); ++rep_) { FRESH(); odd_thin_phase(F, args); REPSEAM(8); } } SEAM(pb + 5); }
             if (RUN(pb + 6)) { FRESH();
                 if (l == 0) { if (EN(9)) gla_g2_phase(F); }
-                else { for (int rep_ = 0; rep_ < NREP(10); ++rep_) { if (EN(10)) { pg8::Gemm g{WS_PTR(bf16, WS_CQN), WS_PTR(bf16, WS_WUQ), MT, 768, args.k_q, args.k_q, args.k_q}; pg8::StaticOrder S; S.init(MT, 768, F.G, F.bx);
+                else { for (int rep_ = 0; rep_ < NREP(10); ++rep_) { FRESH(); if (EN(10)) { pg8::Gemm g{WS_PTR(bf16, WS_CQN), WS_PTR(bf16, WS_WUQ), MT, 768, args.k_q, args.k_q, args.k_q}; pg8::StaticOrder S; S.init(MT, 768, F.G, F.bx);
                          pg8::EpiQ E{WS_PTR(bf16, WS_Q), WS_PTR(float, WS_RT)};
                          pg8::gemm_phase<pg8::EpiQ, pg8::StaticOrder, true, true>(ring, g, S, E); }
                        __syncthreads();
@@ -1164,7 +1192,7 @@
                 SEAM(pb + 6); }
             if (RUN(pb + 7)) { if (l == 0) { if (EN(11)) for (int rep_ = 0; rep_ < NREP(11); ++rep_) { FRESH(); for (int u = F.bx; u < 1024; u += F.G) gla_g3_unit(F, args, u); REPSEAM(11); } } else { if (EN(12)) for (int rep_ = 0; rep_ < NREP(12); ++rep_) { FRESH(); attn_phase(F, args); REPSEAM(12); } } SEAM(pb + 7); }
             if (RUN(pb + 8)) { FRESH(); if (l == 1) { if (EN(13)) for (int rep_ = 0; rep_ < NREP(13); ++rep_) { for (int b = F.bx; b < 128; b += F.G) dcombine_unit(F, args, b); REPSEAM(13); } SEAM(pb + 8); } }
-            if (EN(14) && RUN(pb + 9)) { for (int rep_ = 0; rep_ < NREP(14); ++rep_) {
+            if (EN(14) && RUN(pb + 9)) { for (int rep_ = 0; rep_ < NREP(14); ++rep_) { FRESH();
                 { pg8::Gemm g{OP, WS_PTR(bf16, l ? WS_ODOUT : WS_EVOUT), MP, DM, DM, DM, DM}; pg8::StaticOrder S; S.init(MP, DM, F.G, F.bx);
                   pg8::EpiRes E{X, X, rep_ ? WS_PTR(float, WS_DUMMY) : X, modl + 5 * DM, 1.0f};
                   pg8::gemm_phase<pg8::EpiRes, pg8::StaticOrder, true, true>(ring, g, S, E); }
@@ -1178,6 +1206,12 @@
     if (EN(15) && RUN(42)) { for (int rep_ = 0; rep_ < NREP(15); ++rep_) { FRESH(); final_phase(F, X, (const float*)args.in[34], F.out + O_Y, WS_PTR(float, WS_SLAB), 11, MOD + 9216 + 8 * DM, 0.5f); REPSEAM(15); } }
 #undef RUN
 #undef SEAM
+#undef X
+#undef H
+#undef ACT
+#undef Z
+#undef OP
+#undef MOD
 }
 
 extern "C" void kernel_launch(void* const* d_in, const int* in_sizes, int n_in, void* d_out, int out_size, void* d_ws, size_t ws_size, hipStream_t stream) {
```

Result: faster. 2.536 ms (-2.8%).
